# Kernel tuning notes

Hardware: AMD Instinct MI355X
Metric: run time of the kernel (lower is better)

The kernel has to match this reference:

```python
"""Hybrid decoder trunk with parallel head groups (Hymba-style integration).

Each layer: x -> RMSNorm -> ONE combined input projection whose columns are
partitioned between two head groups that read the same normalised input:
  * HGRN2 group (4 heads, state 128x128): gated linear recurrence with state
    expansion, f = lb + (1-lb) sigmoid(W_f x), S_t = diag(f_t) S_{t-1} + (1-f_t) i_t^T,
    o_t = S_t^T q_t, evaluated chunkwise (lax.scan over chunks of 64).
  * Differential-attention group (4 heads): two rotary softmax maps per head,
    (softmax(Q1K1^T) - lambda softmax(Q2K2^T)) V, swept in 128-query blocks.
Each group output is normalised per head, multiplied by a SiLU gate path of the
group width (Mamba-style widening; for HGRN2 this gate is its output gate), then
the groups are concatenated and passed through ONE output projection and added
to the residual. A final RMSNorm is applied after the stack.

Input : x (BATCH, SEQ, D_MODEL) float32
Output: (BATCH, SEQ, D_MODEL)
"""
import math
import jax, jax.numpy as jnp
from jax import lax
import numpy as np

D_MODEL = 1024
BATCH = 1
SEQ = 16384
DEPTH = 1

D_MIX = D_MODEL
D_HGRN = D_MIX // 2
D_DIFF = D_MIX - D_HGRN
HGRN_EXPAND = 128
HGRN_HEADS = D_HGRN // HGRN_EXPAND
HGRN_DK = HGRN_EXPAND
HGRN_DV = D_HGRN // HGRN_HEADS
HGRN_CHUNK = 64
DIFF_HEADS = 4
DIFF_VDIM = D_DIFF // DIFF_HEADS
DIFF_QKDIM = DIFF_VDIM // 2
Q_BLOCK = 128
ROPE_THETA = 10000.0
NORM_EPS = 1e-6
SUBLN_EPS = 1e-5
LAMBDA_STD = 0.1
SPLIT_WIDTHS = (D_HGRN, D_HGRN, D_HGRN, D_HGRN,
                D_DIFF, D_DIFF, D_DIFF, D_DIFF)
D_IN = sum(SPLIT_WIDTHS)
SPLIT_POINTS = tuple(int(v) for v in np.cumsum(SPLIT_WIDTHS)[:-1])


def rmsnorm(x, w, eps=NORM_EPS):
    xf = x.astype(jnp.float32)
    y = xf * lax.rsqrt(jnp.mean(xf * xf, axis=-1, keepdims=True) + eps)
    return (y * w.astype(jnp.float32)).astype(x.dtype)


def rope_tables(T):
    half = DIFF_QKDIM // 2
    inv_freq = 1.0 / (ROPE_THETA ** (jnp.arange(half, dtype=jnp.float32) / half))
    ang = jnp.arange(T, dtype=jnp.float32)[:, None] * inv_freq[None, :]
    return jnp.cos(ang), jnp.sin(ang)


def apply_rope(t, cos, sin):
    c = cos[:, None, None, :].astype(t.dtype)
    s = sin[:, None, None, :].astype(t.dtype)
    t1, t2 = jnp.split(t, 2, axis=-1)
    return jnp.concatenate([t1 * c - t2 * s, t2 * c + t1 * s], axis=-1)


def hgrn2_mixer(q, f_pre, i, lb):
    """q, f_pre, i: (B, T, D_HGRN); lb: (D_HGRN,) lower bound. Returns (B, T, H, DV) f32."""
    B, T, _ = q.shape
    N = T // HGRN_CHUNK
    f = lb + (1.0 - lb) * jax.nn.sigmoid(f_pre.astype(jnp.float32))
    k = 1.0 - f
    g = jnp.log(f)

    def heads(t, d):
        return t.astype(jnp.float32).reshape(B, N, HGRN_CHUNK, HGRN_HEADS, d).transpose(1, 0, 3, 2, 4)

    qc, kc, gc = heads(q, HGRN_DK), heads(k, HGRN_DK), heads(g, HGRN_DK)
    vc = heads(i, HGRN_DV)
    bc = jnp.cumsum(gc, axis=3)
    causal = jnp.tril(jnp.ones((HGRN_CHUNK, HGRN_CHUNK), dtype=bool))[None, None, :, :, None]

    def step(S, inp):
        q_, k_, v_, b_ = inp
        inter = jnp.einsum('bhcd,bhde->bhce', q_ * jnp.exp(b_), S)
        diff = b_[:, :, :, None, :] - b_[:, :, None, :, :]
        decay = jnp.where(causal, jnp.exp(jnp.where(causal, diff, 0.0)), 0.0)
        A = jnp.einsum('bhtd,bhsd,bhtsd->bhts', q_, k_, decay)
        intra = jnp.einsum('bhts,bhse->bhte', A, v_)
        b_last = b_[:, :, -1, :]
        S_new = jnp.exp(b_last)[..., None] * S + jnp.einsum(
            'bhsd,bhse->bhde', k_ * jnp.exp(b_last[:, :, None, :] - b_), v_)
        return S_new, inter + intra

    S0 = jnp.zeros((B, HGRN_HEADS, HGRN_DK, HGRN_DV), jnp.float32)
    _, ys = lax.scan(step, S0, (qc, kc, vc, bc))
    return ys.transpose(1, 0, 3, 2, 4).reshape(B, T, HGRN_HEADS, HGRN_DV)


def diff_attention(q, k, v, lam):
    """q, k: (B, H, 2, T, dh) rotary-encoded; v: (B, H, T, 2dh); lam scalar f32.
    Returns (B, T, H, 2dh)."""
    B, H, _, T, dh = q.shape
    NB = T // Q_BLOCK
    scale = dh ** -0.5
    q_blocks = q.reshape(B, H, 2, NB, Q_BLOCK, dh).transpose(3, 0, 1, 2, 4, 5)
    q_pos = jnp.arange(T).reshape(NB, Q_BLOCK)
    k_pos = jnp.arange(T)

    def attend(args):
        qb, qp = args
        s = jnp.einsum('bhcqd,bhckd->bhcqk', qb, k).astype(jnp.float32) * scale
        s = jnp.where((qp[:, None] >= k_pos[None, :])[None, None, None], s, -jnp.inf)
        p = jax.nn.softmax(s, axis=-1)
        w = p[:, :, 0] - lam * p[:, :, 1]
        return jnp.einsum('bhqk,bhke->bhqe', w.astype(v.dtype), v)

    o = lax.map(attend, (q_blocks, q_pos))
    return o.transpose(1, 0, 3, 2, 4).reshape(B, T, H, DIFF_VDIM)


def setup_inputs(seed: int = 0) -> dict:
    key = jax.random.key(seed)
    ks = jax.random.split(key, 12)
    f32 = jnp.float32
    x = jax.random.normal(ks[0], (BATCH, SEQ, D_MODEL), f32)
    norm_w = 1.0 + 0.02 * jax.random.normal(ks[1], (DEPTH, D_MODEL), f32)
    w_in = jax.random.normal(ks[2], (DEPTH, D_MODEL, D_IN), f32) * D_MODEL ** -0.5
    hgrn_lb_logits = 0.1 * jax.random.normal(ks[3], (DEPTH + 1, D_HGRN), f32)
    hgrn_norm_w = 1.0 + 0.02 * jax.random.normal(ks[4], (DEPTH, HGRN_DV), f32)
    diff_lambda_q1 = LAMBDA_STD * jax.random.normal(ks[5], (DEPTH, DIFF_QKDIM), f32)
    diff_lambda_k1 = LAMBDA_STD * jax.random.normal(ks[6], (DEPTH, DIFF_QKDIM), f32)
    diff_lambda_q2 = LAMBDA_STD * jax.random.normal(ks[7], (DEPTH, DIFF_QKDIM), f32)
    diff_lambda_k2 = LAMBDA_STD * jax.random.normal(ks[8], (DEPTH, DIFF_QKDIM), f32)
    diff_norm_w = 1.0 + 0.02 * jax.random.normal(ks[9], (DEPTH, DIFF_VDIM), f32)
    w_out = jax.random.normal(ks[10], (DEPTH, D_MIX, D_MODEL), f32) * (D_MIX * 2 * DEPTH) ** -0.5
    final_norm_w = 1.0 + 0.02 * jax.random.normal(ks[11], (D_MODEL,), f32)
    return {"x": x, "norm_w": norm_w, "w_in": w_in, "hgrn_lb_logits": hgrn_lb_logits,
            "hgrn_norm_w": hgrn_norm_w, "diff_lambda_q1": diff_lambda_q1,
            "diff_lambda_k1": diff_lambda_k1, "diff_lambda_q2": diff_lambda_q2,
            "diff_lambda_k2": diff_lambda_k2, "diff_norm_w": diff_norm_w,
            "w_out": w_out, "final_norm_w": final_norm_w}


def reference(x, norm_w, w_in, hgrn_lb_logits, hgrn_norm_w, diff_lambda_q1, diff_lambda_k1,
              diff_lambda_q2, diff_lambda_k2, diff_norm_w, w_out, final_norm_w):
    B, T, _ = x.shape
    cos, sin = rope_tables(T)
    lb_all = jnp.cumsum(jax.nn.softmax(hgrn_lb_logits.astype(jnp.float32), axis=0), axis=0)
    for l in range(DEPTH):
        h = rmsnorm(x, norm_w[l])
        proj = h @ w_in[l].astype(h.dtype)
        hq, hf, hi, hg, dq, dk, dv, dg = jnp.split(proj, SPLIT_POINTS, axis=-1)

        ho = hgrn2_mixer(hq, hf, hi, lb_all[l])
        ho = rmsnorm(ho, hgrn_norm_w[l]).reshape(B, T, D_HGRN)
        ho = ho.astype(x.dtype) * jax.nn.silu(hg)

        qd = apply_rope(dq.reshape(B, T, DIFF_HEADS, 2, DIFF_QKDIM), cos, sin).transpose(0, 2, 3, 1, 4)
        kd = apply_rope(dk.reshape(B, T, DIFF_HEADS, 2, DIFF_QKDIM), cos, sin).transpose(0, 2, 3, 1, 4)
        vd = dv.reshape(B, T, DIFF_HEADS, DIFF_VDIM).transpose(0, 2, 1, 3)
        lambda_init = 0.8 - 0.6 * math.exp(-0.3 * l)
        lam = (jnp.exp(jnp.sum(diff_lambda_q1[l].astype(jnp.float32) * diff_lambda_k1[l].astype(jnp.float32)))
               - jnp.exp(jnp.sum(diff_lambda_q2[l].astype(jnp.float32) * diff_lambda_k2[l].astype(jnp.float32)))
               + lambda_init)
        do = diff_attention(qd, kd, vd, lam)
        do = rmsnorm(do, diff_norm_w[l], SUBLN_EPS) * (1.0 - lambda_init)
        do = do.reshape(B, T, D_DIFF).astype(x.dtype) * jax.nn.silu(dg)

        mix = jnp.concatenate([ho, do], axis=-1)
        x = x + mix @ w_out[l].astype(mix.dtype)
    return rmsnorm(x, final_norm_w)
```

## Files before the change

### kernel.hip

```cpp
#include <hip/hip_runtime.h>
#include <cstdio>
#include <cstdint>

typedef unsigned short bf16_t;
typedef float f32x4 __attribute__((ext_vector_type(4)));
typedef float f32x2 __attribute__((ext_vector_type(2)));
typedef unsigned u32x4 __attribute__((ext_vector_type(4)));
typedef unsigned u32x2 __attribute__((ext_vector_type(2)));
typedef __bf16 bf16x2_t __attribute__((ext_vector_type(2)));

constexpr int T = 16384, DM = 1024, DIN = 4096, DH = 512;
constexpr int NH = 4, HD = 128;
constexpr float NORM_EPS = 1e-6f, SUBLN_EPS = 1e-5f;
constexpr float LAMBDA_INIT = 0.2f;
constexpr float QSCALE = 0.125f * 1.4426950408889634f;

constexpr size_t MiB = 1u << 20;
constexpr size_t WS_CTL = 0;
constexpr size_t WS_COS = 1 * MiB, WS_SIN = 3 * MiB;
constexpr size_t WS_WOUT = 5 * MiB;
constexpr size_t WS_WIN = 8 * MiB;
constexpr size_t WS_XN = 16 * MiB;
constexpr size_t WS_MIX = 16 * MiB;
constexpr size_t WS_HQ = 48 * MiB;
constexpr size_t WS_G = 64 * MiB;
constexpr size_t WS_HI = 96 * MiB;
constexpr size_t WS_HG = 112 * MiB;
constexpr size_t WS_DQ = 128 * MiB;
constexpr size_t WS_DK = 144 * MiB;
constexpr size_t WS_DV = 160 * MiB;
constexpr size_t WS_DG = 176 * MiB;
constexpr size_t WS_US = 192 * MiB;
constexpr size_t WS_BS = 208 * MiB;
constexpr size_t WS_OTMP = 210 * MiB;
constexpr int CT_LAM = 16;
constexpr int CT_LB = 1024;
constexpr int CT_ROWSQ = 16384;

struct Params {
    const float* x; const float* norm_w; const float* w_in; const float* lb_logits; const float* hgrn_norm_w;
    const float* lq1; const float* lk1; const float* lq2; const float* lk2; const float* diff_norm_w; const float* w_out; const float* final_norm_w;
    float* out; unsigned char* ws;
};

__device__ __forceinline__ float bf2f(bf16_t h) { return __uint_as_float((unsigned)h << 16); }
__device__ __forceinline__ unsigned pk2(float lo, float hi) { f32x2 v = {lo, hi}; bf16x2_t b = __builtin_convertvector(v, bf16x2_t); return __builtin_bit_cast(unsigned, b); }
__device__ __forceinline__ bf16_t f2bf(float f) { return (bf16_t)(pk2(f, 0.f) & 0xffffu); }
__device__ __forceinline__ float wave_sum(float v) {
#pragma unroll
    for (int o = 1; o < 64; o <<= 1) v += __shfl_xor(v, o);
    return v;
}
__device__ __forceinline__ float sigmoidf_(float v) { return 1.0f / (1.0f + __expf(-v)); }
__device__ __forceinline__ float siluf_(float v) { return v / (1.0f + __expf(-v)); }

__host__ __device__ __forceinline__ int win_orig_col(int np) {
    if (np < 2048 || np >= 3072) return np;
    const int base = np & ~63, p = np & 63;
    return base + (p >> 1) + 32 * (p & 1);
}

__device__ __forceinline__ void epi8(const Params& P, int type, int t, int c, const float* v) {
    unsigned char* ws = P.ws;
    const size_t off = (size_t)t * DH + c;
    if (type == 1) {
        const float* lb = (const float*)(ws + WS_CTL) + CT_LB + c;
        float g[8];
#pragma unroll
        for (int j = 0; j < 8; ++j) { const float l = lb[j]; const float f = l + (1.0f - l) * sigmoidf_(v[j]); g[j] = __logf(f); }
        float* G = (float*)(ws + WS_G) + off;
        *(f32x4*)G = (f32x4){g[0], g[1], g[2], g[3]}; *(f32x4*)(G + 4) = (f32x4){g[4], g[5], g[6], g[7]};
        return;
    }
    float o[8];
    size_t base;
    if (type == 3 || type == 7) {
#pragma unroll
        for (int j = 0; j < 8; ++j) o[j] = siluf_(v[j]);
        base = (type == 3) ? WS_HG : WS_DG;
    } else if (type == 4 || type == 5) {
        const int i0 = (c & 63) >> 1;
        const f32x4 cs = *(const f32x4*)((const float*)(ws + WS_COS) + (size_t)t * 32 + i0);
        const f32x4 sn = *(const f32x4*)((const float*)(ws + WS_SIN) + (size_t)t * 32 + i0);
        const float sc = (type == 4) ? QSCALE : 1.0f;
#pragma unroll
        for (int j = 0; j < 4; ++j) { const float x1 = v[2 * j], x2 = v[2 * j + 1];
            o[2 * j] = (x1 * cs[j] - x2 * sn[j]) * sc; o[2 * j + 1] = (x2 * cs[j] + x1 * sn[j]) * sc; }
        base = (type == 4) ? WS_DQ : WS_DK;
    } else {
#pragma unroll
        for (int j = 0; j < 8; ++j) o[j] = v[j];
        base = (type == 0) ? WS_HQ : (type == 2) ? WS_HI : WS_DV;
    }
    u32x4 w = {pk2(o[0], o[1]), pk2(o[2], o[3]), pk2(o[4], o[5]), pk2(o[6], o[7])};
    *(u32x4*)((bf16_t*)(ws + base) + off) = w;
}

__device__ __forceinline__ void prologue_phase(const Params& P, int bid, int nblk, float* scr  ) {
    const int tid = threadIdx.x, lane = tid & 63, wave = tid >> 6, nwv = blockDim.x >> 6;
    const int gw = bid * nwv + wave, NGW = nblk * nwv;
    unsigned char* ws = P.ws;
    if (bid == 0 && wave == 0) {
        float a = P.lq1[lane] * P.lk1[lane], b = P.lq2[lane] * P.lk2[lane];
        a = wave_sum(a); b = wave_sum(b);
        if (lane == 0) ((float*)(ws + WS_CTL))[CT_LAM] = __expf(a) - __expf(b) + LAMBDA_INIT;
    }
    if (bid == 0) {
        for (int c = tid; c < DH; c += blockDim.x) { const float l0 = P.lb_logits[c], l1 = P.lb_logits[DH + c]; ((float*)(ws + WS_CTL))[CT_LB + c] = 1.0f / (1.0f + __expf(l1 - l0)); }
    }
    for (int idx = bid * blockDim.x + tid; idx < T * 32; idx += nblk * blockDim.x) {
        const int t = idx >> 5, i = idx & 31;
        const float invf = 1.0f / exp2f((float)i * (13.287712379549449f / 32.0f));
        const float ang = (float)t * invf;
        const double rev = (double)ang * 0.15915494309189535;
        const float fr = (float)(rev - __builtin_rint(rev));
        ((float*)(ws + WS_COS))[idx] = __builtin_amdgcn_cosf(fr);
        ((float*)(ws + WS_SIN))[idx] = __builtin_amdgcn_sinf(fr);
    }
    float* s = scr + wave * (64 * 33);
    constexpr int I_IN = (DM / 64) * (DIN / 32), I_OUT = (DM / 64) * (DM / 32);
    for (int it = gw; it < I_IN + I_OUT; it += NGW) {
        const bool isin = it < I_IN; const int r = isin ? it : it - I_IN;
        const float* W = isin ? P.w_in : P.w_out; const int N = isin ? DIN : DM;
        bf16_t* WT = (bf16_t*)(ws + (isin ? WS_WIN : WS_WOUT));
        const int nblkn = N / 32, kb = r / nblkn, nb = r % nblkn, k0 = 64 * kb, n0 = 32 * nb;
        const int ncol = isin ? win_orig_col(n0 + (lane & 31)) : n0 + (lane & 31);
#pragma unroll 8
        for (int i = 0; i < 32; ++i) { const int kk = 2 * i + (lane >> 5); s[kk * 33 + (lane & 31)] = W[(size_t)(k0 + kk) * N + ncol]; }
        __builtin_amdgcn_wave_barrier(); asm volatile("s_waitcnt lgkmcnt(0)" ::: "memory");
        const int c = lane & 7;
#pragma unroll
        for (int j = 0; j < 4; ++j) { const int n = (lane >> 3) + 8 * j; const float* q = s + (8 * c) * 33 + n;
            u32x4 o; o.x = pk2(q[0 * 33], q[1 * 33]); o.y = pk2(q[2 * 33], q[3 * 33]); o.z = pk2(q[4 * 33], q[5 * 33]); o.w = pk2(q[6 * 33], q[7 * 33]);
            *(u32x4*)(WT + (size_t)(n0 + n) * DM + k0 + 8 * c) = o; }
        __builtin_amdgcn_wave_barrier(); asm volatile("s_waitcnt lgkmcnt(0)" ::: "memory");
    }
    for (int m = gw; m < T; m += NGW) {
        const f32x4* xr = (const f32x4*)(P.x + (size_t)m * DM) + lane; const f32x4* wr = (const f32x4*)P.norm_w + lane;
        f32x4 v[4]; float ss = 0.f;
#pragma unroll
        for (int j = 0; j < 4; ++j) { v[j] = xr[64 * j]; ss += (v[j].x * v[j].x + v[j].y * v[j].y) + (v[j].z * v[j].z + v[j].w * v[j].w); }
        const float rstd = 1.0f / sqrtf(wave_sum(ss) * (1.0f / DM) + NORM_EPS);
        u32x2* o8 = (u32x2*)((bf16_t*)(ws + WS_XN) + (size_t)m * DM) + lane;
#pragma unroll
        for (int j = 0; j < 4; ++j) { const f32x4 w = wr[64 * j]; u32x2 o; o.x = pk2(v[j].x * rstd * w.x, v[j].y * rstd * w.y); o.y = pk2(v[j].z * rstd * w.z, v[j].w * rstd * w.w); o8[64 * j] = o; }
    }
}

__global__ void __launch_bounds__(512) k_prologue(Params P) {
    __shared__ float scr[8 * 64 * 33];
    prologue_phase(P, blockIdx.x, gridDim.x, scr);
}

__global__ void __launch_bounds__(256) k_naive_gemm_in(Params P) {
    __shared__ float As[64][33], Bs[64][33];
    const bf16_t* A = (const bf16_t*)(P.ws + WS_XN); const bf16_t* B = (const bf16_t*)(P.ws + WS_WIN);
    const int tid = threadIdx.x, ty = tid >> 3, tx = tid & 7, m0 = blockIdx.y * 64, n0 = blockIdx.x * 64;
    float acc[2][8] = {};
    const int lr = tid >> 2, lk = (tid & 3) * 8;
    for (int k0 = 0; k0 < DM; k0 += 32) {
        const u32x4 a = *(const u32x4*)(A + (size_t)(m0 + lr) * DM + k0 + lk), b = *(const u32x4*)(B + (size_t)(n0 + lr) * DM + k0 + lk);
#pragma unroll
        for (int j = 0; j < 4; ++j) { As[lr][lk + 2 * j] = __uint_as_float(a[j] << 16); As[lr][lk + 2 * j + 1] = __uint_as_float(a[j] & 0xffff0000u);
            Bs[lr][lk + 2 * j] = __uint_as_float(b[j] << 16); Bs[lr][lk + 2 * j + 1] = __uint_as_float(b[j] & 0xffff0000u); }
        __syncthreads();
#pragma unroll 8
        for (int k = 0; k < 32; ++k) { const float a0 = As[2 * ty][k], a1 = As[2 * ty + 1][k];
#pragma unroll
            for (int j = 0; j < 8; ++j) { const float bv = Bs[8 * tx + j][k]; acc[0][j] += a0 * bv; acc[1][j] += a1 * bv; } }
        __syncthreads();
    }
    const int nc = n0 + 8 * tx, type = nc >> 9, c = nc & 511;
    epi8(P, type, m0 + 2 * ty, c, acc[0]); epi8(P, type, m0 + 2 * ty + 1, c, acc[1]);
}

__global__ void __launch_bounds__(128) k_naive_hgrn(Params P) {
    __shared__ float qs[32][128], fs[32][128];
    const int h = blockIdx.x, e = threadIdx.x;
    const bf16_t* HQ = (const bf16_t*)(P.ws + WS_HQ); const float* G = (const float*)(P.ws + WS_G); const bf16_t* HI = (const bf16_t*)(P.ws + WS_HI);
    float* OT = (float*)(P.ws + WS_OTMP);
    float S[128];
#pragma unroll
    for (int d = 0; d < 128; ++d) S[d] = 0.f;
    for (int t0 = 0; t0 < T; t0 += 32) {
        for (int i = 0; i < 32; ++i) { qs[i][e] = bf2f(HQ[(size_t)(t0 + i) * DH + h * HD + e]); fs[i][e] = __expf(G[(size_t)(t0 + i) * DH + h * HD + e]); }
        __syncthreads();
        for (int i = 0; i < 32; ++i) {
            const float v = bf2f(HI[(size_t)(t0 + i) * DH + h * HD + e]); float o = 0.f;
#pragma unroll
            for (int d = 0; d < 128; ++d) { const float f = fs[i][d]; S[d] = f * S[d] + (1.0f - f) * v; o += qs[i][d] * S[d]; }
            OT[(size_t)(t0 + i) * DH + h * HD + e] = o;
        }
        __syncthreads();
    }
}
__global__ void __launch_bounds__(256) k_naive_hgrn_norm(Params P) {
    const int lane = threadIdx.x & 63, gw = (blockIdx.x * blockDim.x + threadIdx.x) >> 6, ngw = (gridDim.x * blockDim.x) >> 6;
    const float* OT = (const float*)(P.ws + WS_OTMP); const bf16_t* HG = (const bf16_t*)(P.ws + WS_HG); bf16_t* MIX = (bf16_t*)(P.ws + WS_MIX);
    for (int r = gw; r < T * NH; r += ngw) {
        const int t = r >> 2, h = r & 3; const size_t off = (size_t)t * DH + h * HD + 2 * lane;
        const float a = OT[off], b = OT[off + 1];
        const float rs = 1.0f / sqrtf(wave_sum(a * a + b * b) * (1.0f / HD) + NORM_EPS);
        const float y0 = a * rs * P.hgrn_norm_w[2 * lane] * bf2f(HG[off]), y1 = b * rs * P.hgrn_norm_w[2 * lane + 1] * bf2f(HG[off + 1]);
        *(unsigned*)(MIX + (size_t)t * DM + h * HD + 2 * lane) = pk2(y0, y1);
    }
}

__global__ void __launch_bounds__(256) k_naive_attn(Params P) {
    __shared__ float Kt[32][128], Vt[32][128];
    const int tid = threadIdx.x, tl = tid >> 2, vq = tid & 3, h = blockIdx.y, t0 = (gridDim.x - 1 - blockIdx.x) * 64, t = t0 + tl;
    const bf16_t* DQ = (const bf16_t*)(P.ws + WS_DQ); const bf16_t* DK = (const bf16_t*)(P.ws + WS_DK); const bf16_t* DV = (const bf16_t*)(P.ws + WS_DV);
    const bf16_t* DG = (const bf16_t*)(P.ws + WS_DG); bf16_t* MIX = (bf16_t*)(P.ws + WS_MIX);
    const float lam = ((const float*)(P.ws + WS_CTL))[CT_LAM];
    float q1[64], q2[64], o1[32], o2[32];
#pragma unroll
    for (int d = 0; d < 64; ++d) { q1[d] = bf2f(DQ[(size_t)t * DH + h * HD + d]); q2[d] = bf2f(DQ[(size_t)t * DH + h * HD + 64 + d]); }
#pragma unroll
    for (int j = 0; j < 32; ++j) { o1[j] = 0.f; o2[j] = 0.f; }
    float m1 = -1e30f, m2 = -1e30f, l1 = 0.f, l2 = 0.f;
    const int nt = (t0 + 64) / 32;
    for (int kt = 0; kt < nt; ++kt) {
        const int s0 = kt * 32;
        for (int i = tid; i < 32 * 128; i += 256) { const int r = i >> 7, c = i & 127; Kt[r][c] = bf2f(DK[(size_t)(s0 + r) * DH + h * HD + c]); Vt[r][c] = bf2f(DV[(size_t)(s0 + r) * DH + h * HD + c]); }
        __syncthreads();
        for (int s = 0; s < 32; ++s) {
            if (s0 + s <= t) {
                float a = 0.f, b = 0.f;
#pragma unroll
                for (int d = 0; d < 64; ++d) { a += q1[d] * Kt[s][d]; b += q2[d] * Kt[s][64 + d]; }
                { const float mn = fmaxf(m1, a), al = exp2f(m1 - mn), p = exp2f(a - mn); l1 = l1 * al + p; m1 = mn;
#pragma unroll
                  for (int j = 0; j < 32; ++j) o1[j] = o1[j] * al + p * Vt[s][vq * 32 + j]; }
                { const float mn = fmaxf(m2, b), al = exp2f(m2 - mn), p = exp2f(b - mn); l2 = l2 * al + p; m2 = mn;
#pragma unroll
                  for (int j = 0; j < 32; ++j) o2[j] = o2[j] * al + p * Vt[s][vq * 32 + j]; }
            }
        }
        __syncthreads();
    }
    const float i1 = 1.0f / l1, i2 = lam / l2; float ss = 0.f;
#pragma unroll
    for (int j = 0; j < 32; ++j) { o1[j] = o1[j] * i1 - o2[j] * i2; ss += o1[j] * o1[j]; }
    ss += __shfl_xor(ss, 1); ss += __shfl_xor(ss, 2);
    const float rs = (1.0f - LAMBDA_INIT) / sqrtf(ss * (1.0f / HD) + SUBLN_EPS);
#pragma unroll
    for (int j = 0; j < 32; j += 2) {
        const int c = vq * 32 + j;
        const float y0 = o1[j] * rs * P.diff_norm_w[c] * bf2f(DG[(size_t)t * DH + h * HD + c]), y1 = o1[j + 1] * rs * P.diff_norm_w[c + 1] * bf2f(DG[(size_t)t * DH + h * HD + c + 1]);
        *(unsigned*)(MIX + (size_t)t * DM + DH + h * HD + c) = pk2(y0, y1);
    }
}

__global__ void __launch_bounds__(256) k_naive_gemm_out(Params P) {
    __shared__ float As[64][33], Bs[32][65];
    const bf16_t* A = (const bf16_t*)(P.ws + WS_MIX);
    const int tid = threadIdx.x, ty = tid >> 3, tx = tid & 7, m0 = blockIdx.y * 64, n0 = blockIdx.x * 64;
    float acc[2][8] = {};
    const int lr = tid >> 2, lk = (tid & 3) * 8;
    for (int k0 = 0; k0 < DM; k0 += 32) {
        const u32x4 a = *(const u32x4*)(A + (size_t)(m0 + lr) * DM + k0 + lk);
#pragma unroll
        for (int j = 0; j < 4; ++j) { As[lr][lk + 2 * j] = __uint_as_float(a[j] << 16); As[lr][lk + 2 * j + 1] = __uint_as_float(a[j] & 0xffff0000u); }
        for (int i = tid; i < 32 * 64; i += 256) { const int kk = i >> 6, nn = i & 63; Bs[kk][nn] = P.w_out[(size_t)(k0 + kk) * DM + n0 + nn]; }
        __syncthreads();
#pragma unroll 8
        for (int k = 0; k < 32; ++k) { const float a0 = As[2 * ty][k], a1 = As[2 * ty + 1][k];
#pragma unroll
            for (int j = 0; j < 8; ++j) { const float bv = Bs[k][8 * tx + j]; acc[0][j] += a0 * bv; acc[1][j] += a1 * bv; } }
        __syncthreads();
    }
#pragma unroll
    for (int r = 0; r < 2; ++r) { const size_t off = (size_t)(m0 + 2 * ty + r) * DM + n0 + 8 * tx;
#pragma unroll
        for (int j = 0; j < 8; ++j) P.out[off + j] = P.x[off + j] + acc[r][j]; }
}
__global__ void __launch_bounds__(256) k_final_norm(Params P) {
    const int lane = threadIdx.x & 63, gw = (blockIdx.x * blockDim.x + threadIdx.x) >> 6, ngw = (gridDim.x * blockDim.x) >> 6;
    for (int m = gw; m < T; m += ngw) {
        f32x4* yr = (f32x4*)(P.out + (size_t)m * DM) + lane; const f32x4* wr = (const f32x4*)P.final_norm_w + lane;
        f32x4 v[4]; float ss = 0.f;
#pragma unroll
        for (int j = 0; j < 4; ++j) { v[j] = yr[64 * j]; ss += (v[j].x * v[j].x + v[j].y * v[j].y) + (v[j].z * v[j].z + v[j].w * v[j].w); }
        const float rstd = 1.0f / sqrtf(wave_sum(ss) * (1.0f / DM) + NORM_EPS);
#pragma unroll
        for (int j = 0; j < 4; ++j) { const f32x4 w = wr[64 * j]; yr[64 * j] = (f32x4){v[j].x * rstd * w.x, v[j].y * rstd * w.y, v[j].z * rstd * w.z, v[j].w * rstd * w.w}; }
    }
}


namespace pg8 {
#define PG8_LAS __attribute__((address_space(3)))
typedef short bf16x8 __attribute__((ext_vector_type(8)));
constexpr int BM = 256, BK = 64, HALF = 128, HTB = HALF * BK * 2  , STAGE_BYTES = 8 * HTB, NXCD = 8, WGM = 8;
__host__ __device__ __forceinline__ int lds_byte(int r, int c) { const int st = (r >> 4) * 2 + (c >> 5), rr = r & 15, cc = c & 31, ob = rr * 64 + cc * 2; return st * 1024 + (ob ^ (((ob >> 9) & 1) << 5)); }
__host__ __device__ __forceinline__ void stage_rc(int b, int& R, int& C) { const int st = b / 1024, sb = b % 1024, swz = sb ^ (((sb >> 9) & 1) << 5); R = (st >> 1) * 16 + swz / 64; C = (st & 1) * 32 + (swz % 64) / 2; }
__host__ __device__ __forceinline__ int perm32(int rho) { const int n = rho >> 4, i = rho & 15; return 8 * (i >> 2) + 4 * n + (i & 3); }
struct Unit { int pm, pn; };
struct Gemm { const bf16_t* A; const bf16_t* Bt; int M, N, K; };
struct StaticOrder {
    int nM, nN, nwg, G, c;
    __host__ __device__ void init(int M, int N, int G_, int c_) { nM = M / BM; nN = N / BM; nwg = nM * nN; G = G_; c = c_; }
    __host__ __device__ bool next(int i, Unit& u) const {
        const long L = (long)i * G + c; if (L >= nwg) return false;
        int wgid = (int)L; { const int q = nwg / NXCD, r = nwg % NXCD, xcd = wgid % NXCD, off = wgid / NXCD; wgid = (xcd < r ? xcd * (q + 1) : r * (q + 1) + (xcd - r) * q) + off; }
        const int nig = WGM * nN, gid = wgid / nig, fm = gid * WGM, gsz = (nM - fm) < WGM ? (nM - fm) : WGM;
        u.pm = fm + ((wgid % nig) % gsz); u.pn = (wgid % nig) / gsz; return true;
    }
    __device__ __forceinline__ void a_ready(const Unit&) const {}
    __device__ __forceinline__ void done(const Unit&) const {}
};
template <class Epi, class Sched, bool ALIGN_EPI = false, bool SP2 = false>
__device__ __forceinline__ void gemm_phase(PG8_LAS unsigned char* lds, const Gemm g, const Sched& S, const Epi& E) {
    const int tid = threadIdx.x, wid = __builtin_amdgcn_readfirstlane(tid >> 6), lane = tid & 63, wr = wid >> 2, wc = wid & 3, fr = lane & 15, fq = lane >> 4;
    const int K = g.K, nt = K / BK;
    unsigned voffA[2], voffB[2];
#pragma unroll
    for (int i = 0; i < 2; ++i) { int R, C; stage_rc(tid * 16 + i * 8192, R, C); const int Rb = Epi::PERM ? ((R & ~31) + perm32(R & 31)) : R;
        voffA[i] = (unsigned)(R * K + C) * 2u; voffB[i] = (unsigned)(Rb * K + C) * 2u; }
    const size_t kstep = (size_t)(BK * 2);
    const size_t hstep = (size_t)HALF * K * 2;
    const size_t tstep = 2 * hstep;
    const unsigned ldsw = (unsigned)wid * 1024u;
    const int aoff = lds_byte(wr * 64 + fr, fq * 8), boff = lds_byte(wc * 32 + fr, fq * 8);
#define PG8_SA(b, h) (((b) * 2 + (h)) * HTB)
#define PG8_SB(b, h) ((4 + (b) * 2 + (h)) * HTB)
#define PG8_STAGE(bufoff, gbase, voff) do { _Pragma("unroll") for (int _i = 0; _i < 2; ++_i) \
        __builtin_amdgcn_global_load_lds((const unsigned*)((const char*)(gbase) + (voff)[_i]), (PG8_LAS unsigned*)(lds + (bufoff) + ldsw + _i * 8192), 16, 0, 0); } while (0)
#define PG8_LDA(dst, b, h) do { _Pragma("unroll") for (int m = 0; m < 4; ++m) _Pragma("unroll") for (int k = 0; k < 2; ++k) dst[m][k] = *(const PG8_LAS bf16x8*)(lds + PG8_SA(b, h) + aoff + m * 2048 + k * 1024); } while (0)
#define PG8_LDB(dst, b, h) do { _Pragma("unroll") for (int n = 0; n < 2; ++n) _Pragma("unroll") for (int k = 0; k < 2; ++k) dst[n][k] = *(const PG8_LAS bf16x8*)(lds + PG8_SB(b, h) + boff + n * 2048 + k * 1024); } while (0)
#define PG8_MMA(ai, bj, At, Bt) do { __builtin_amdgcn_s_setprio(1); _Pragma("unroll") for (int m = 0; m < 4; ++m) _Pragma("unroll") for (int n = 0; n < 2; ++n) _Pragma("unroll") for (int k = 0; k < 2; ++k) \
        acc[ai][bj][m][n] = __builtin_amdgcn_mfma_f32_16x16x32_bf16(Bt[n][k], At[m][k], acc[ai][bj][m][n], 0, 0, 0); __builtin_amdgcn_s_setprio(0); } while (0)
#define PG8_WAIT_V(n) asm volatile("s_waitcnt vmcnt(" #n ")" ::: "memory")
#define PG8_WAIT_L(n) asm volatile("s_waitcnt lgkmcnt(" #n ")" ::: "memory")
#define PG8_BAR __builtin_amdgcn_s_barrier()
#define PG8_SCHED __builtin_amdgcn_sched_barrier(0)
    Unit cur, nxt; int ui = 0;
    if (!S.next(0, cur)) return;
    f32x4 acc[2][2][4][2];
#pragma unroll
    for (int a = 0; a < 2; ++a)
#pragma unroll
        for (int b = 0; b < 2; ++b)
#pragma unroll
            for (int m = 0; m < 4; ++m)
#pragma unroll
                for (int n = 0; n < 2; ++n) acc[a][b][m][n] = (f32x4){0.f, 0.f, 0.f, 0.f};
    bf16x8 At[4][2], B0[2][2], B1[2][2];
    const char* cA = (const char*)g.A + (size_t)cur.pm * tstep; const char* cB = (const char*)g.Bt + (size_t)cur.pn * tstep;
    S.a_ready(cur);
    if constexpr (SP2) {
        PG8_STAGE(PG8_SB(0, 0), cB, voffB); PG8_STAGE(PG8_SB(0, 1), cB + hstep, voffB); PG8_STAGE(PG8_SA(0, 0), cA, voffA); PG8_STAGE(PG8_SA(0, 1), cA + hstep, voffA);
        if (wr == 1) PG8_BAR;
        PG8_WAIT_V(2); PG8_BAR;
        PG8_STAGE(PG8_SB(1, 0), cB + kstep, voffB); PG8_STAGE(PG8_SA(1, 0), cA + kstep, voffA); PG8_STAGE(PG8_SB(1, 1), cB + hstep + kstep, voffB);
        PG8_WAIT_V(6); PG8_BAR;
    } else {
        PG8_STAGE(PG8_SB(0, 0), cB, voffB); PG8_STAGE(PG8_SA(0, 0), cA, voffA); PG8_STAGE(PG8_SB(0, 1), cB + hstep, voffB); PG8_STAGE(PG8_SA(0, 1), cA + hstep, voffA);
        if (wr == 1) PG8_BAR;
        PG8_WAIT_V(4); PG8_BAR;
        PG8_STAGE(PG8_SB(1, 0), cB + kstep, voffB); PG8_STAGE(PG8_SA(1, 0), cA + kstep, voffA); PG8_STAGE(PG8_SB(1, 1), cB + hstep + kstep, voffB);
        PG8_WAIT_V(6); PG8_BAR;
    }
    for (;;) {
        const bool has_next = S.next(ui + 1, nxt);
        const char* nA = has_next ? (const char*)g.A + (size_t)nxt.pm * tstep : cA; const char* nB = has_next ? (const char*)g.Bt + (size_t)nxt.pn * tstep : cB;
        for (int t = 0; t < nt; t += 2) {
            const bool last = (t == nt - 2);
            const char* a1 = cA + (size_t)(t + 1) * kstep;
            const char* a2 = last ? nA : cA + (size_t)(t + 2) * kstep; const char* b2 = last ? nB : cB + (size_t)(t + 2) * kstep;
            const char* a3 = a2 + kstep; const char* b3 = b2 + kstep;
            if (last && has_next) S.a_ready(nxt);
            if constexpr (SP2) {
            PG8_LDB(B0, 0, 0); PG8_LDB(B1, 0, 1); PG8_SCHED; PG8_LDA(At, 0, 0); PG8_STAGE(PG8_SA(1, 1), a1 + hstep, voffA);
            PG8_WAIT_V(8); PG8_WAIT_L(0); PG8_BAR; PG8_MMA(0, 0, At, B0); PG8_MMA(0, 1, At, B1); PG8_BAR; PG8_SCHED;
            PG8_LDA(At, 0, 1); PG8_STAGE(PG8_SB(0, 0), b2, voffB); PG8_STAGE(PG8_SB(0, 1), b2 + hstep, voffB); PG8_STAGE(PG8_SA(0, 0), a2, voffA);
            PG8_WAIT_V(8); PG8_WAIT_L(0); PG8_BAR; PG8_MMA(1, 0, At, B0); PG8_MMA(1, 1, At, B1); PG8_BAR; PG8_SCHED;
            PG8_LDB(B0, 1, 0); PG8_LDB(B1, 1, 1); PG8_SCHED; PG8_LDA(At, 1, 0); PG8_STAGE(PG8_SA(0, 1), a2 + hstep, voffA);
            PG8_WAIT_V(8); PG8_WAIT_L(0); PG8_BAR; PG8_MMA(0, 0, At, B0); PG8_MMA(0, 1, At, B1); PG8_BAR; PG8_SCHED;
            PG8_LDA(At, 1, 1); PG8_STAGE(PG8_SB(1, 0), b3, voffB); PG8_STAGE(PG8_SB(1, 1), b3 + hstep, voffB); PG8_STAGE(PG8_SA(1, 0), a3, voffA);
            PG8_WAIT_V(8); PG8_WAIT_L(0); PG8_BAR; PG8_MMA(1, 0, At, B0); PG8_MMA(1, 1, At, B1); PG8_BAR; PG8_SCHED;
            } else {
            PG8_LDB(B0, 0, 0); PG8_SCHED; PG8_LDA(At, 0, 0); PG8_STAGE(PG8_SA(1, 1), a1 + hstep, voffA);
            PG8_WAIT_L(8); PG8_BAR; PG8_WAIT_L(0); PG8_MMA(0, 0, At, B0); PG8_BAR; PG8_SCHED;
            PG8_LDB(B1, 0, 1); PG8_STAGE(PG8_SB(0, 0), b2, voffB);
            PG8_BAR; PG8_WAIT_L(0); PG8_MMA(0, 1, At, B1); PG8_BAR;
            PG8_LDA(At, 0, 1); PG8_STAGE(PG8_SA(0, 0), a2, voffA);
            PG8_BAR; PG8_WAIT_L(0); PG8_MMA(1, 0, At, B0); PG8_BAR; PG8_SCHED;
            PG8_STAGE(PG8_SB(0, 1), b2 + hstep, voffB);
            PG8_WAIT_V(6); PG8_BAR; PG8_MMA(1, 1, At, B1); PG8_BAR;
            PG8_LDB(B0, 1, 0); PG8_SCHED; PG8_LDA(At, 1, 0); PG8_STAGE(PG8_SA(0, 1), a2 + hstep, voffA);
            PG8_WAIT_L(8); PG8_BAR; PG8_WAIT_L(0); PG8_MMA(0, 0, At, B0); PG8_BAR; PG8_SCHED;
            PG8_LDB(B1, 1, 1); PG8_STAGE(PG8_SB(1, 0), b3, voffB);
            PG8_BAR; PG8_WAIT_L(0); PG8_MMA(0, 1, At, B1); PG8_BAR;
            PG8_LDA(At, 1, 1); PG8_STAGE(PG8_SA(1, 0), a3, voffA);
            PG8_BAR; PG8_WAIT_L(0); PG8_MMA(1, 0, At, B0); PG8_BAR; PG8_SCHED;
            PG8_STAGE(PG8_SB(1, 1), b3 + hstep, voffB);
            PG8_WAIT_V(6); PG8_BAR; PG8_MMA(1, 1, At, B1); PG8_BAR;
            }
        }
        if constexpr (ALIGN_EPI) { if (wr == 0) PG8_BAR; }
        if constexpr (!Epi::AFTER_DRAIN) { E(acc, cur, wr, wc, fr, fq); S.done(cur); }
        if (!has_next) break;
#pragma unroll
        for (int a = 0; a < 2; ++a)
#pragma unroll
            for (int b = 0; b < 2; ++b)
#pragma unroll
                for (int m = 0; m < 4; ++m)
#pragma unroll
                    for (int n = 0; n < 2; ++n) acc[a][b][m][n] = (f32x4){0.f, 0.f, 0.f, 0.f};
        cur = nxt; cA = nA; cB = nB; ++ui;
        if constexpr (ALIGN_EPI) { if (wr == 1) PG8_BAR; }
    }
    PG8_WAIT_V(0);
    if constexpr (!ALIGN_EPI) { if (wr == 0) PG8_BAR; }
    PG8_BAR;
    if constexpr (Epi::AFTER_DRAIN) { E.fused(acc, cur, wr, wc, fr, fq, lds, wid, lane); S.done(cur); }
#undef PG8_SA
#undef PG8_SB
#undef PG8_STAGE
#undef PG8_LDA
#undef PG8_LDB
#undef PG8_MMA
#undef PG8_WAIT_V
#undef PG8_WAIT_L
#undef PG8_BAR
#undef PG8_SCHED
}
}

struct EpiIn {
    static constexpr bool PERM = true, AFTER_DRAIN = false;
    Params P;
    template <int TYPE> __device__ __forceinline__ void run(const f32x4 (&acc)[2][2][4][2], const pg8::Unit& u, int wr, int wc, int fr, int fq) const {
        const int row0 = u.pm * pg8::BM + wr * 64 + fr, c0 = (u.pn & 1) * 256 + wc * 32 + 8 * fq;
#pragma unroll
        for (int ai = 0; ai < 2; ++ai)
#pragma unroll
            for (int m = 0; m < 4; ++m)
#pragma unroll
                for (int bj = 0; bj < 2; ++bj) {
                    const f32x4 v0 = acc[ai][bj][m][0], v1 = acc[ai][bj][m][1];
                    const float v[8] = {v0[0], v0[1], v0[2], v0[3], v1[0], v1[1], v1[2], v1[3]};
                    epi8(P, TYPE, row0 + ai * pg8::HALF + m * 16, c0 + bj * pg8::HALF, v);
                }
    }
    __device__ __forceinline__ void operator()(const f32x4 (&acc)[2][2][4][2], const pg8::Unit& u, int wr, int wc, int fr, int fq) const {
        switch (u.pn >> 1) {
            case 0: run<0>(acc, u, wr, wc, fr, fq); break; case 1: run<1>(acc, u, wr, wc, fr, fq); break;
            case 2: run<2>(acc, u, wr, wc, fr, fq); break; case 3: run<3>(acc, u, wr, wc, fr, fq); break;
            case 4: run<4>(acc, u, wr, wc, fr, fq); break; case 5: run<5>(acc, u, wr, wc, fr, fq); break;
            case 6: run<6>(acc, u, wr, wc, fr, fq); break; default: run<7>(acc, u, wr, wc, fr, fq); break;
        }
    }
};
struct EpiOut {
    static constexpr bool PERM = false, AFTER_DRAIN = false;
    Params P;
    __device__ __forceinline__ void operator()(const f32x4 (&acc)[2][2][4][2], const pg8::Unit& u, int wr, int wc, int fr, int fq) const {
        float* rowsq = (float*)(P.ws + WS_CTL) + CT_ROWSQ;
        const int col0 = u.pn * pg8::BM + wc * 32 + 4 * fq;
#pragma unroll
        for (int ai = 0; ai < 2; ++ai)
#pragma unroll
            for (int m = 0; m < 4; ++m) {
                const int r = u.pm * pg8::BM + ai * pg8::HALF + wr * 64 + m * 16 + fr; const size_t off = (size_t)r * DM + col0; float ss = 0.f;
#pragma unroll
                for (int bj = 0; bj < 2; ++bj)
#pragma unroll
                    for (int n = 0; n < 2; ++n) { const f32x4 xv = *(const f32x4*)(P.x + off + bj * pg8::HALF + n * 16); const f32x4 y = xv + acc[ai][bj][m][n];
                        ss += (y[0] * y[0] + y[1] * y[1]) + (y[2] * y[2] + y[3] * y[3]); *(f32x4*)(P.out + off + bj * pg8::HALF + n * 16) = y; }
                ss += __shfl_xor(ss, 16); ss += __shfl_xor(ss, 32);
                if (fq == 0) atomicAdd(rowsq + r, ss);
            }
    }
};

namespace att {
typedef short bf16x8 __attribute__((ext_vector_type(8)));
typedef short s16x4 __attribute__((ext_vector_type(4)));
typedef float f32x16 __attribute__((ext_vector_type(16)));
constexpr int QBLK = 32, KVBLK = 64, QB = 128;
constexpr int SHM_V = KVBLK * 128 * 2, SHM_K = KVBLK * 128 * 2;
constexpr int OFF_V = 0, OFF_K = 2 * SHM_V, OFF_WS = 2 * SHM_V + 2 * SHM_K, OFF_X = OFF_WS + 8 * 64 * 4, LDS_BYTES = OFF_X + 4 * 4096 * 4;
constexpr float THR = 8.f;
#define KSWZ(row, colB) ((row) * 256 + ((colB) ^ (((row) & 7) << 4)))
#define SBAR() __builtin_amdgcn_sched_barrier(0)
__device__ __forceinline__ int v_st(int k, int c) { const int kk = (k & ~0xC) | ((k & 4) << 1) | ((k & 8) >> 1); return ((kk >> 3) * 4 + (c >> 5)) * 512 + ((kk & 7) * 32 + (c & 31)) * 2; }
__device__ __forceinline__ int v_rd_base(int lane) { return ((lane & 3) << 3) | (((lane >> 2) & 3) << 6) | (((lane >> 4) & 1) << 5) | (((lane >> 5) & 1) << 8); }
constexpr int v_rd_off(int d0, int ks, int half) { return d0 * 512 + ks * 4096 + half * 2048; }
__device__ __forceinline__ int crow(int r, int hi) { return (r & 3) + 8 * (r >> 2) + 4 * hi; }
__device__ __forceinline__ unsigned cvtpk(float lo, float hi) { unsigned r; asm volatile("v_cvt_pk_bf16_f32 %0, %1, %2" : "=v"(r) : "v"(lo), "v"(hi)); return r; }
__device__ __forceinline__ void mask_tile(f32x16& p0, f32x16& p1, int dq) {
    const float NEG = -__builtin_inff();
#pragma unroll
    for (int r = 0; r < 16; ++r) { const int c = (r & 3) + 8 * (r >> 2); if (dq - c < 0) p0[r] = NEG; if (dq - c - 32 < 0) p1[r] = NEG; }
}
__device__ __forceinline__ void partialSM(f32x16& p0, f32x16& p1, float& m_reg, float& mn, float& alpha) {
    float pmax = p0[0];
#pragma unroll
    for (int r = 1; r < 16; ++r) pmax = fmaxf(pmax, p0[r]);
#pragma unroll
    for (int r = 0; r < 16; ++r) pmax = fmaxf(pmax, p1[r]);
    { auto rr = __builtin_amdgcn_permlane32_swap(__float_as_uint(pmax), __float_as_uint(pmax), false, false);
      pmax = fmaxf(__uint_as_float(rr[0]), __uint_as_float(rr[1])); }
    if (__builtin_expect(__all((pmax - m_reg) <= THR), 1)) { mn = m_reg; alpha = 1.f; }
    else { mn = fmaxf(m_reg, pmax); alpha = __builtin_amdgcn_exp2f(m_reg - mn); m_reg = mn; }
#pragma unroll
    for (int r = 0; r < 16; ++r) p0[r] = p0[r] - mn;
#pragma unroll
    for (int r = 0; r < 16; ++r) p1[r] = p1[r] - mn;
#pragma unroll
    for (int r = 0; r < 16; ++r) p0[r] = __builtin_amdgcn_exp2f(p0[r]);
}
__device__ __forceinline__ void finishSM(f32x16& p0, f32x16& p1, float alpha, float& l_reg, bf16x8& pa0, bf16x8& pa1, bf16x8& pa2, bf16x8& pa3) {
#pragma unroll
    for (int r = 0; r < 16; ++r) p1[r] = __builtin_amdgcn_exp2f(p1[r]);
    float ps = 0;
#pragma unroll
    for (int r = 0; r < 16; ++r) ps += p0[r];
#pragma unroll
    for (int r = 0; r < 16; ++r) ps += p1[r];
    { auto rr = __builtin_amdgcn_permlane32_swap(__float_as_uint(ps), __float_as_uint(ps), false, false);
      ps = __uint_as_float(rr[0]) + __uint_as_float(rr[1]); }
    l_reg = l_reg * alpha + ps;
#define PK4(P, B_, OUT) do { unsigned a0 = cvtpk(P[B_+0], P[B_+1]), a1 = cvtpk(P[B_+2], P[B_+3]);                          \
        unsigned b0 = cvtpk(P[B_+4], P[B_+5]), b1 = cvtpk(P[B_+6], P[B_+7]);                                             \
        auto r0 = __builtin_amdgcn_permlane32_swap(a0, b0, false, false); auto r1 = __builtin_amdgcn_permlane32_swap(a1, b1, false, false); \
        u32x4 w = {r0[0], r1[0], r0[1], r1[1]}; OUT = *reinterpret_cast<bf16x8*>(&w); } while (0)
    PK4(p0, 0, pa0); PK4(p0, 8, pa1); PK4(p1, 0, pa2); PK4(p1, 8, pa3);
#undef PK4
}
template <int KB>
__device__ __forceinline__ void qkt(f32x16& p0, f32x16& p1, const char* K_lds, int r32, int hi, int comp, const bf16x8* qr) {
    p0 = f32x16{}; p1 = f32x16{};
    const char* kb[4];
#pragma unroll
    for (int dd = 0; dd < 4; ++dd) kb[dd] = K_lds + KB * SHM_K + KSWZ(r32, (dd * 16 + hi * 8) * 2) + comp * 128;
#pragma unroll
    for (int d0 = 0; d0 < 4; ++d0) { const char* a = kb[d0];
        bf16x8 b0 = *reinterpret_cast<const bf16x8*>(a);
        bf16x8 b1 = *reinterpret_cast<const bf16x8*>(a + 32 * 256);
        p0 = __builtin_amdgcn_mfma_f32_32x32x16_bf16(b0, qr[d0], p0, 0, 0, 0);
        p1 = __builtin_amdgcn_mfma_f32_32x32x16_bf16(b1, qr[d0], p1, 0, 0, 0); }
}
template <int VB>
__device__ __forceinline__ void pv_tile(f32x16* o, int vb0, bf16x8 pa0, bf16x8 pa1, bf16x8 pa2, bf16x8 pa3) {
#define TRRD(dst, off) asm volatile("ds_read_b64_tr_b16 %0, %1 offset:%2" : "=&v"(dst) : "v"(vb0), "i"(off) : "memory")
#define PV_D0(d0) do { s16x4 l0, l1, l2, l3, h0, h1, h2, h3; constexpr int b_ = VB * SHM_V + v_rd_off(d0, 0, 0);   \
        TRRD(l0, b_); TRRD(h0, b_ + 2048); TRRD(l1, b_ + 4096); TRRD(h1, b_ + 6144); TRRD(l2, b_ + 8192); TRRD(h2, b_ + 10240); TRRD(l3, b_ + 12288); TRRD(h3, b_ + 14336); \
        asm volatile("s_waitcnt lgkmcnt(0)" ::: "memory"); SBAR();   \
        o[d0] = __builtin_amdgcn_mfma_f32_32x32x16_bf16(pa0, (bf16x8){l0[0], l0[1], l0[2], l0[3], h0[0], h0[1], h0[2], h0[3]}, o[d0], 0, 0, 0);   \
        o[d0] = __builtin_amdgcn_mfma_f32_32x32x16_bf16(pa1, (bf16x8){l1[0], l1[1], l1[2], l1[3], h1[0], h1[1], h1[2], h1[3]}, o[d0], 0, 0, 0);   \
        o[d0] = __builtin_amdgcn_mfma_f32_32x32x16_bf16(pa2, (bf16x8){l2[0], l2[1], l2[2], l2[3], h2[0], h2[1], h2[2], h2[3]}, o[d0], 0, 0, 0);   \
        o[d0] = __builtin_amdgcn_mfma_f32_32x32x16_bf16(pa3, (bf16x8){l3[0], l3[1], l3[2], l3[3], h3[0], h3[1], h3[2], h3[3]}, o[d0], 0, 0, 0); } while (0)
    PV_D0(0); PV_D0(1); PV_D0(2); PV_D0(3);
#undef PV_D0
#undef TRRD
}

__device__ __forceinline__ void attn_unit(const Params& P, int h, int qb, char* lds) {
    const int tid = threadIdx.x, wid = __builtin_amdgcn_readfirstlane(tid >> 6), lane = tid & 63, r32 = lane & 31, hi = lane >> 5;
    const int comp = wid >> 2, wq = wid & 3;
    const int q0 = qb * QB, NT = 2 * qb + 2;
    const int qlo = q0 + wq * QBLK, qm = qlo + r32 - 4 * hi;
    const bf16_t* DQ = (const bf16_t*)(P.ws + WS_DQ); const bf16_t* Kh = (const bf16_t*)(P.ws + WS_DK) + h * HD; const bf16_t* Vh = (const bf16_t*)(P.ws + WS_DV) + h * HD;
    char* V_lds = lds + OFF_V; char* K_lds = lds + OFF_K;
    float* ws = (float*)(lds + OFF_WS) + wid * 64; float* li_l = ws; float* al_l = ws + 32;
    float m_reg = -1e30f, l_reg = 0; f32x16 o[4] = {};
    const int sr = tid >> 4, sc = (tid & 15) * 8, vst0 = v_st(sr, sc), vst1 = v_st(32 + sr, sc), kws = KSWZ(sr, sc * 2);
    const int vb0 = (int)(uintptr_t)V_lds + v_rd_base(lane);
    bf16x8 qr[4];
#pragma unroll
    for (int d0 = 0; d0 < 4; ++d0) qr[d0] = *(const bf16x8*)(DQ + (size_t)(qlo + r32) * DH + h * HD + comp * 64 + d0 * 16 + hi * 8);
    bf16x8 st_v0, st_v1, st_k0, st_k1;
#define ROWP(p, k0, rr) ((p) + (size_t)((k0) + (rr)) * DH + sc)
#define VMW() asm volatile("s_waitcnt vmcnt(0)" ::: "memory")
#define SLOAD(k0) do { st_v0 = *(const bf16x8*)ROWP(Vh, k0, sr); st_v1 = *(const bf16x8*)ROWP(Vh, k0, 32 + sr); st_k0 = *(const bf16x8*)ROWP(Kh, k0, sr); st_k1 = *(const bf16x8*)ROWP(Kh, k0, 32 + sr); } while (0)
#define SWRITE(bf) do { *(bf16x8*)(V_lds + (bf) * SHM_V + vst0) = st_v0; *(bf16x8*)(V_lds + (bf) * SHM_V + vst1) = st_v1; \
                        *(bf16x8*)(K_lds + (bf) * SHM_K + kws) = st_k0; *(bf16x8*)(K_lds + (bf) * SHM_K + kws + 32 * 256) = st_k1; } while (0)
#define RESC(a) do { if (__any((a) < 1.f)) { if (hi == 0) al_l[r32] = (a); asm volatile("s_waitcnt lgkmcnt(0)" ::: "memory");              \
                     _Pragma("unroll") for (int d_ = 0; d_ < 4; ++d_) _Pragma("unroll") for (int r = 0; r < 16; ++r) o[d_][r] *= al_l[crow(r, hi)]; } } while (0)
#define KBASE(t) ((t) * KVBLK)
#define MASKT(P0_, P1_, t) do { const int kb_ = KBASE(t); if (kb_ + KVBLK - 1 > qlo) mask_tile(P0_, P1_, qm - kb_); } while (0)
    f32x16 pA0, pA1, pB0, pB1; float mnA, mnB, alA, alB; bf16x8 pa0, pa1, pa2, pa3;
    SLOAD(KBASE(0)); VMW(); SWRITE(0); SBAR();
    SLOAD(KBASE(1));
    __syncthreads();
    SBAR(); qkt<0>(pA0, pA1, K_lds, r32, hi, comp, qr);
    MASKT(pA0, pA1, 0); partialSM(pA0, pA1, m_reg, mnA, alA);
    VMW(); SWRITE(1);
    __syncthreads();
#define HALF_STEP(PX0, PX1, mnX, alX, PY0, PY1, alY, t, KB, VB, SB) do {                                                      \
        SBAR(); qkt<KB>(PX0, PX1, K_lds, r32, hi, comp, qr);                                                                  \
        finishSM(PY0, PY1, alY, l_reg, pa0, pa1, pa2, pa3); SBAR();                                                           \
        if ((t) + 1 < NT) { SLOAD(KBASE((t) + 1)); SBAR(); }                                                                  \
        pv_tile<VB>(o, vb0, pa0, pa1, pa2, pa3); MASKT(PX0, PX1, (t)); partialSM(PX0, PX1, m_reg, mnX, alX);                  \
        __syncthreads();                                                                                                      \
        if ((t) + 1 < NT) { VMW(); SWRITE(SB); }                                                                              \
        RESC(alX); __syncthreads(); } while (0)
    for (int t = 1; t + 1 < NT; t += 2) {
        HALF_STEP(pB0, pB1, mnB, alB, pA0, pA1, alA, t, 1, 0, 0);
        HALF_STEP(pA0, pA1, mnA, alA, pB0, pB1, alB, t + 1, 0, 1, 1);
    }
    SBAR(); qkt<1>(pB0, pB1, K_lds, r32, hi, comp, qr); SBAR();
    finishSM(pA0, pA1, alA, l_reg, pa0, pa1, pa2, pa3); SBAR();
    pv_tile<0>(o, vb0, pa0, pa1, pa2, pa3);
    MASKT(pB0, pB1, NT - 1); partialSM(pB0, pB1, m_reg, mnB, alB); RESC(alB);
    finishSM(pB0, pB1, alB, l_reg, pa0, pa1, pa2, pa3); SBAR(); pv_tile<1>(o, vb0, pa0, pa1, pa2, pa3);
    if (hi == 0) li_l[r32] = l_reg; asm volatile("s_waitcnt lgkmcnt(0)" ::: "memory");
    float rli[16];
#pragma unroll
    for (int r = 0; r < 16; ++r) rli[r] = __builtin_amdgcn_rcpf(li_l[crow(r, hi)]);
    float* X = (float*)(lds + OFF_X) + wq * 4096;
    if (comp == 1) {
        const float lam = ((const float*)(P.ws + WS_CTL))[CT_LAM];
#pragma unroll
        for (int d0 = 0; d0 < 4; ++d0)
#pragma unroll
            for (int r = 0; r < 16; ++r) X[(d0 * 16 + r) * 64 + lane] = o[d0][r] * rli[r] * lam;
    }
    __syncthreads();
    if (comp == 0) {
        float ss[16];
#pragma unroll
        for (int r = 0; r < 16; ++r) { float s = 0.f;
#pragma unroll
            for (int d0 = 0; d0 < 4; ++d0) { const float v = o[d0][r] * rli[r] - X[(d0 * 16 + r) * 64 + lane]; o[d0][r] = v; s += v * v; }
            ss[r] = s; }
#pragma unroll
        for (int r = 0; r < 16; ++r) { float s = ss[r]; s += __shfl_xor(s, 1); s += __shfl_xor(s, 2); s += __shfl_xor(s, 4); s += __shfl_xor(s, 8); s += __shfl_xor(s, 16);
            ss[r] = (1.0f - LAMBDA_INIT) / sqrtf(s * (1.0f / HD) + SUBLN_EPS); }
        const bf16_t* DG = (const bf16_t*)(P.ws + WS_DG) + h * HD; bf16_t* MIX = (bf16_t*)(P.ws + WS_MIX) + DH + h * HD;
        float nw[4];
#pragma unroll
        for (int d0 = 0; d0 < 4; ++d0) nw[d0] = P.diff_norm_w[d0 * 32 + r32];
#pragma unroll
        for (int r = 0; r < 16; ++r) { const int t = qlo + crow(r, hi);
#pragma unroll
            for (int d0 = 0; d0 < 4; ++d0) { const int d = d0 * 32 + r32;
                const float y = o[d0][r] * ss[r] * nw[d0] * bf2f(DG[(size_t)t * DH + d]);
                const float yn = __shfl_xor(y, 1);
                if ((r32 & 1) == 0) *(unsigned*)(MIX + (size_t)t * DM + d) = pk2(y, yn); } }
    }
    __syncthreads();
#undef ROWP
#undef VMW
#undef SLOAD
#undef SWRITE
#undef RESC
#undef KBASE
#undef MASKT
#undef HALF_STEP
}
__device__ __forceinline__ void attn_phase(const Params& P, int vcu, int nblk, char* lds) {
    for (int it = vcu; it < 256; it += nblk) { const int h = it >> 6, j = it & 63; attn_unit(P, h, 127 - j, lds); attn_unit(P, h, j, lds); }
}
#undef KSWZ
#undef SBAR
}

namespace hg {
typedef short bf16x8 __attribute__((ext_vector_type(8)));
typedef short s16x4 __attribute__((ext_vector_type(4)));
typedef float f32x16 __attribute__((ext_vector_type(16)));
typedef __attribute__((address_space(3))) unsigned char lds_u8;
constexpr int RS_Q = 272, RS_T = 320, RS_P = 144, RS_O = 528;
constexpr int OFF_QT = 0, OFF_KT = 17408, OFF_OO = 0, OFF_KH = 34816, OFF_VV = 55296, OFF_ST = 75776, OFF_PP = 110592, OFF_GT = 119808, OFF_BM = 123904, OFF_BL = 124416, LDS_BYTES = 124928;
__device__ __forceinline__ int crow(int r, int hi) { return (r & 3) + 8 * (r >> 2) + 4 * hi; }
__device__ __forceinline__ bf16x8 ld128(const lds_u8* p) { return *(const __attribute__((address_space(3))) bf16x8*)p; }
typedef short v4i16_t __attribute__((ext_vector_type(4)));
__device__ __forceinline__ s16x4 vtr(const lds_u8* p) { return __builtin_bit_cast(s16x4, __builtin_amdgcn_ds_read_tr16_b64_v4i16((__attribute__((address_space(3))) v4i16_t*)p)); }
__device__ __forceinline__ bf16x8 tr_frag(const lds_u8* base, int RS, int kbase, int nbase, int lane) {
    const lds_u8* p = base + (kbase + 8 * (lane >> 5) + ((lane & 15) >> 2)) * RS + (nbase + 16 * ((lane >> 4) & 1) + 4 * (lane & 3)) * 2;
    const s16x4 lo = vtr(p), hi = vtr(p + 4 * RS);
    return (bf16x8){lo[0], lo[1], lo[2], lo[3], hi[0], hi[1], hi[2], hi[3]};
}
#define MFMA32(a, b, c) __builtin_amdgcn_mfma_f32_32x32x16_bf16((a), (b), (c), 0, 0, 0)

template <bool FULL>
__device__ __forceinline__ void chunk_prep(const Params& P, int h, int tc, lds_u8* lds, float& bs0, float& bs1) {
    const int tid = threadIdx.x, d2 = tid & 63, rg = tid >> 6;
    const float* Gp = (const float*)(P.ws + WS_G) + (size_t)(tc + 8 * rg) * DH + h * HD + 2 * d2;
    const bf16_t* Qp = (const bf16_t*)(P.ws + WS_HQ) + (size_t)(tc + 8 * rg) * DH + h * HD + 2 * d2;
    const bf16_t* Vp = (const bf16_t*)(P.ws + WS_HI) + (size_t)(tc + (tid >> 4)) * DH + h * HD + (tid & 15) * 8;
    f32x2 g[8]; unsigned qraw[8];
#pragma unroll
    for (int i = 0; i < 8; ++i) { g[i] = *(const f32x2*)(Gp + (size_t)i * DH); if (FULL) qraw[i] = *(const unsigned*)(Qp + (size_t)i * DH); }
    const u32x4 va = *(const u32x4*)Vp, vb = *(const u32x4*)(Vp + (size_t)32 * DH);
    f32x2 cs[8]; float c0 = 0.f, c1 = 0.f;
#pragma unroll
    for (int i = 0; i < 8; ++i) { c0 += g[i].x; c1 += g[i].y; cs[i] = (f32x2){c0, c1}; }
    __attribute__((address_space(3))) float* GT = (__attribute__((address_space(3))) float*)(lds + OFF_GT);
    *(__attribute__((address_space(3))) f32x2*)(GT + rg * 128 + 2 * d2) = (f32x2){c0, c1};
    *(__attribute__((address_space(3))) u32x4*)(lds + OFF_VV + (tid >> 4) * RS_T + (tid & 15) * 16) = va;
    *(__attribute__((address_space(3))) u32x4*)(lds + OFF_VV + ((tid >> 4) + 32) * RS_T + (tid & 15) * 16) = vb;
    __syncthreads();
    float p0 = 0.f, p1 = 0.f, m0 = 0.f, m1 = 0.f, t0 = 0.f, t1 = 0.f;
#pragma unroll
    for (int j = 0; j < 8; ++j) { const f32x2 t = *(__attribute__((address_space(3))) f32x2*)(GT + j * 128 + 2 * d2);
        if (j < rg) { p0 += t.x; p1 += t.y; } if (j < 4) { m0 += t.x; m1 += t.y; } t0 += t.x; t1 += t.y; }
    if (rg == 0) { *(__attribute__((address_space(3))) f32x2*)(lds + OFF_BM + d2 * 8) = (f32x2){m0, m1}; *(__attribute__((address_space(3))) f32x2*)(lds + OFF_BL + d2 * 8) = (f32x2){t0, t1}; }
    bs0 += t0; bs1 += t1;
#pragma unroll
    for (int i = 0; i < 8; ++i) {
        const int row = 8 * rg + i; const float b0 = p0 + cs[i].x, b1 = p1 + cs[i].y;
        const float k0 = 1.0f - __expf(g[i].x), k1 = 1.0f - __expf(g[i].y);
        *(__attribute__((address_space(3))) unsigned*)(lds + OFF_KH + row * RS_T + d2 * 4) = pk2(k0 * __expf(t0 - b0), k1 * __expf(t1 - b1));
        if (FULL) {
            const float q0 = __uint_as_float(qraw[i] << 16), q1 = __uint_as_float(qraw[i] & 0xffff0000u);
            *(__attribute__((address_space(3))) unsigned*)(lds + OFF_QT + row * RS_Q + d2 * 4) = pk2(q0 * __expf(b0 - m0), q1 * __expf(b1 - m1));
            *(__attribute__((address_space(3))) unsigned*)(lds + OFF_KT + row * RS_Q + d2 * 4) = pk2(k0 * __expf(m0 - b0), k1 * __expf(m1 - b1));
        }
    }
    __syncthreads();
}
__device__ __forceinline__ void state_update(lds_u8* lds, f32x16 (&S)[2], int w, int lane) {
    const int db = w >> 1, hi = lane >> 5;
    const __attribute__((address_space(3))) float* BL = (const __attribute__((address_space(3))) float*)(lds + OFF_BL);
#pragma unroll
    for (int g4 = 0; g4 < 4; ++g4) { const f32x4 bl = *(const __attribute__((address_space(3))) f32x4*)(BL + 32 * db + 8 * g4 + 4 * hi);
#pragma unroll
        for (int q = 0; q < 4; ++q) { const float f = __expf(bl[q]); S[0][4 * g4 + q] *= f; S[1][4 * g4 + q] *= f; } }
#pragma unroll
    for (int ks = 0; ks < 4; ++ks) {
        const bf16x8 a = tr_frag(lds + OFF_KH, RS_T, 16 * ks, 32 * db, lane);
        const bf16x8 b0 = tr_frag(lds + OFF_VV, RS_T, 16 * ks, 32 * (2 * (w & 1)), lane), b1 = tr_frag(lds + OFF_VV, RS_T, 16 * ks, 32 * (2 * (w & 1) + 1), lane);
        S[0] = MFMA32(a, b0, S[0]); S[1] = MFMA32(a, b1, S[1]);
    }
}
__device__ __forceinline__ float* us_ptr(const Params& P, int sc, int h, int w, int j, int lane) {
    return (float*)(P.ws + WS_US) + ((size_t)(sc * NH + h) * HD + 32 * (w >> 1)) * HD + 32 * (2 * (w & 1) + j) + (lane & 31);
}
__device__ __forceinline__ void local_item(const Params& P, int sc, int h, lds_u8* lds) {
    const int tid = threadIdx.x, w = __builtin_amdgcn_readfirstlane(tid >> 6), lane = tid & 63, hi = lane >> 5;
    f32x16 S[2] = {}; float bs0 = 0.f, bs1 = 0.f;
    for (int c = 0; c < 4; ++c) {
        chunk_prep<false>(P, h, sc * 256 + c * 64, lds, bs0, bs1);
        state_update(lds, S, w, lane);
        __syncthreads();
    }
#pragma unroll
    for (int j = 0; j < 2; ++j) { float* up = us_ptr(P, sc, h, w, j, lane);
#pragma unroll
        for (int r = 0; r < 16; ++r) up[(size_t)crow(r, hi) * HD] = S[j][r]; }
    if (tid < 64) *(f32x2*)((float*)(P.ws + WS_BS) + (size_t)(sc * NH + h) * HD + 2 * tid) = (f32x2){bs0, bs1};
}
__device__ __forceinline__ void local_phase(const Params& P, int vcu, int nblk, lds_u8* lds) { for (int it = vcu; it < 256; it += nblk) local_item(P, it >> 2, it & 3, lds); }
__device__ __forceinline__ void scan_phase(const Params& P, int bid, int nblk) {
    const int tid = threadIdx.x; if (tid >= 256) return;
    float* US = (float*)(P.ws + WS_US); const float* BS = (const float*)(P.ws + WS_BS);
    for (int i = bid * 256 + tid; i < NH * HD * HD; i += nblk * 256) {
        const int hd = i >> 7; float s = 0.f;
        for (int sc0 = 0; sc0 < 64; sc0 += 8) {
            float u[8], a[8];
#pragma unroll
            for (int k = 0; k < 8; ++k) { u[k] = US[(size_t)(sc0 + k) * (NH * HD * HD) + i]; a[k] = BS[(size_t)(sc0 + k) * (NH * HD) + hd]; }
#pragma unroll
            for (int k = 0; k < 8; ++k) { US[(size_t)(sc0 + k) * (NH * HD * HD) + i] = s; s = __expf(a[k]) * s + u[k]; }
        }
    }
}
__device__ __forceinline__ void out_item(const Params& P, int sc, int h, lds_u8* lds) {
    const int tid = threadIdx.x, w = __builtin_amdgcn_readfirstlane(tid >> 6), lane = tid & 63, r32 = lane & 31, hi = lane >> 5;
    f32x16 S[2]; float bs0 = 0.f, bs1 = 0.f;
#pragma unroll
    for (int j = 0; j < 2; ++j) { const float* up = us_ptr(P, sc, h, w, j, lane);
#pragma unroll
        for (int r = 0; r < 16; ++r) S[j][r] = up[(size_t)crow(r, hi) * HD]; }
    const int tb = w >> 2, eb = w & 3, db = w >> 1;
    for (int c = 0; c < 4; ++c) {
        const int tc = sc * 256 + c * 64;
        chunk_prep<true>(P, h, tc, lds, bs0, bs1);
        { const __attribute__((address_space(3))) float* BM = (const __attribute__((address_space(3))) float*)(lds + OFF_BM);
#pragma unroll
          for (int g4 = 0; g4 < 4; ++g4) { const int d0 = 32 * db + 8 * g4 + 4 * hi; const f32x4 bm = *(const __attribute__((address_space(3))) f32x4*)(BM + d0);
              const float f0 = __expf(bm[0]), f1 = __expf(bm[1]), f2 = __expf(bm[2]), f3 = __expf(bm[3]);
#pragma unroll
              for (int j = 0; j < 2; ++j) { const int e = 32 * (2 * (w & 1) + j) + r32;
                  *(__attribute__((address_space(3))) u32x2*)(lds + OFF_ST + e * RS_Q + d0 * 2) = (u32x2){pk2(S[j][4 * g4] * f0, S[j][4 * g4 + 1] * f1), pk2(S[j][4 * g4 + 2] * f2, S[j][4 * g4 + 3] * f3)}; } } }
        if (w < 3) {
            const int sb = (w == 2) ? 1 : 0, tb2 = (w >= 1) ? 1 : 0; f32x16 acc = {};
#pragma unroll
            for (int ks = 0; ks < 8; ++ks) { const bf16x8 a = ld128(lds + OFF_KT + (32 * sb + r32) * RS_Q + (16 * ks + 8 * hi) * 2), b = ld128(lds + OFF_QT + (32 * tb2 + r32) * RS_Q + (16 * ks + 8 * hi) * 2);
                acc = MFMA32(a, b, acc); }
            const int t = 32 * tb2 + r32;
#pragma unroll
            for (int g4 = 0; g4 < 4; ++g4) { const int s0 = 32 * sb + 8 * g4 + 4 * hi; float v[4];
#pragma unroll
                for (int q = 0; q < 4; ++q) v[q] = (s0 + q <= t) ? acc[4 * g4 + q] : 0.f;
                *(__attribute__((address_space(3))) u32x2*)(lds + OFF_PP + t * RS_P + s0 * 2) = (u32x2){pk2(v[0], v[1]), pk2(v[2], v[3])}; }
        }
        __syncthreads();
        f32x16 o = {};
#pragma unroll
        for (int ks = 0; ks < 8; ++ks) { const bf16x8 a = ld128(lds + OFF_QT + (32 * tb + r32) * RS_Q + (16 * ks + 8 * hi) * 2), b = ld128(lds + OFF_ST + (32 * eb + r32) * RS_Q + (16 * ks + 8 * hi) * 2);
            o = MFMA32(a, b, o); }
#pragma unroll
        for (int ks = 0; ks < 4; ++ks) if (ks < 2 * (tb + 1)) { const bf16x8 a = ld128(lds + OFF_PP + (32 * tb + r32) * RS_P + (16 * ks + 8 * hi) * 2), b = tr_frag(lds + OFF_VV, RS_T, 16 * ks, 32 * eb, lane);
            o = MFMA32(a, b, o); }
        state_update(lds, S, w, lane);
        __syncthreads();
        { __attribute__((address_space(3))) float* OO = (__attribute__((address_space(3))) float*)(lds + OFF_OO);
#pragma unroll
          for (int r = 0; r < 16; ++r) OO[(32 * tb + crow(r, hi)) * (RS_O / 4) + 32 * eb + r32] = o[r]; }
        __syncthreads();
        { const int t = tid >> 3, e0 = (tid & 7) * 16; const __attribute__((address_space(3))) f32x4* orow = (const __attribute__((address_space(3))) f32x4*)(lds + OFF_OO + t * RS_O + e0 * 4);
          f32x4 v[4]; float ss = 0.f;
#pragma unroll
          for (int k = 0; k < 4; ++k) { v[k] = orow[k]; ss += (v[k].x * v[k].x + v[k].y * v[k].y) + (v[k].z * v[k].z + v[k].w * v[k].w); }
          ss += __shfl_xor(ss, 1); ss += __shfl_xor(ss, 2); ss += __shfl_xor(ss, 4);
          const float rs = 1.0f / sqrtf(ss * (1.0f / HD) + NORM_EPS);
          const bf16_t* hgp = (const bf16_t*)(P.ws + WS_HG) + (size_t)(tc + t) * DH + h * HD + e0; const u32x4 ga = *(const u32x4*)hgp, gb = *(const u32x4*)(hgp + 8);
          const f32x4* nw = (const f32x4*)(P.hgrn_norm_w + e0); float y[16];
#pragma unroll
          for (int k = 0; k < 4; ++k) { const f32x4 n4 = nw[k]; const unsigned g01 = (k < 2) ? ga[2 * k] : gb[2 * (k - 2)], g23 = (k < 2) ? ga[2 * k + 1] : gb[2 * (k - 2) + 1];
              y[4 * k] = v[k].x * rs * n4.x * __uint_as_float(g01 << 16); y[4 * k + 1] = v[k].y * rs * n4.y * __uint_as_float(g01 & 0xffff0000u);
              y[4 * k + 2] = v[k].z * rs * n4.z * __uint_as_float(g23 << 16); y[4 * k + 3] = v[k].w * rs * n4.w * __uint_as_float(g23 & 0xffff0000u); }
          bf16_t* mp = (bf16_t*)(P.ws + WS_MIX) + (size_t)(tc + t) * DM + h * HD + e0;
          *(u32x4*)mp = (u32x4){pk2(y[0], y[1]), pk2(y[2], y[3]), pk2(y[4], y[5]), pk2(y[6], y[7])};
          *(u32x4*)(mp + 8) = (u32x4){pk2(y[8], y[9]), pk2(y[10], y[11]), pk2(y[12], y[13]), pk2(y[14], y[15])}; }
        __syncthreads();
    }
}
__device__ __forceinline__ void out_phase(const Params& P, int vcu, int nblk, lds_u8* lds) { for (int it = vcu; it < 256; it += nblk) out_item(P, it >> 2, it & 3, lds); }
#undef MFMA32
}


#define LAS __attribute__((address_space(3)))
#define XB_TMO      128
#define XB_XCNT(j)  (256  + 64 * (j))
#define XB_XSUB(j)  (1280 + 64 * (j))
#define XB_XGEN(j)  (2304 + 64 * (j))
#define XB_TOP      3328
#define XB_TOPGEN   3392
#define XCD_BAR_WORDS 3456
#define XB_SPIN_CAP (1u << 18)
__device__ __forceinline__ unsigned xb_ld(unsigned* p)              { return __hip_atomic_load(p, __ATOMIC_RELAXED, __HIP_MEMORY_SCOPE_AGENT); }
__device__ __forceinline__ unsigned xb_add(unsigned* p, unsigned v) { return __hip_atomic_fetch_add(p, v, __ATOMIC_RELAXED, __HIP_MEMORY_SCOPE_AGENT); }
__device__ __forceinline__ unsigned xb_xcc_id() { return (unsigned)__builtin_amdgcn_s_getreg((3 << 11) | 20) & 0xFu; }
#define XB_SPIN(cond, bar) do { unsigned _sp = 0; while (cond) { __builtin_amdgcn_s_sleep(1); \
    if ((++_sp & 255u) == 0u) { if (xb_ld(&(bar)[XB_TMO])) break; if (_sp > XB_SPIN_CAP) { atomicAdd(&(bar)[XB_TMO], 1u); break; } } } } while (0)
struct XcdBarrier { unsigned* bar; unsigned x; volatile LAS unsigned* st; };
__device__ __forceinline__ XcdBarrier xcd_barrier_post(unsigned* bar, volatile LAS unsigned* st) {
    XcdBarrier b; b.bar = bar; b.x = xb_xcc_id(); b.st = st;
    if (threadIdx.x == 0) (void)xb_add(&bar[XB_XCNT(b.x)], 1u);
    return b;
}
__device__ __forceinline__ void xcd_barrier_complete(unsigned* bar, unsigned x, unsigned& nloc, unsigned& nx) {
    const unsigned G = gridDim.x * gridDim.y * gridDim.z;
    unsigned sum, cnt, mine, sp = 0u;
    for (;;) {
        sum = 0u; cnt = 0u; mine = 0u;
#pragma unroll
        for (unsigned j = 0; j < 16; ++j) { const unsigned c = xb_ld(&bar[XB_XCNT(j)]); sum += c; cnt += (c > 0u) ? 1u : 0u; mine = (j == x) ? c : mine; }
        if (sum == G) break;
        __builtin_amdgcn_s_sleep(1);
        if ((++sp & 255u) == 0u) { if (xb_ld(&bar[XB_TMO])) break; if (sp > XB_SPIN_CAP) { atomicAdd(&bar[XB_TMO], 1u); break; } }
    }
    nloc = mine > 0u ? mine : 1u; nx = cnt > 0u ? cnt : 1u;
}
__device__ __forceinline__ void xcd_barrier(const XcdBarrier& b) {
    asm volatile("s_waitcnt vmcnt(0)" ::: "memory");
    __syncthreads();
    if (threadIdx.x == 0) {
        unsigned* bar = b.bar;
        __builtin_amdgcn_s_waitcnt(0);
        unsigned nloc = b.st[0], nx = b.st[1];
        if (nloc == 0u) { xcd_barrier_complete(bar, b.x, nloc, nx); b.st[0] = nloc; b.st[1] = nx; }
        const unsigned old = xb_add(&bar[XB_XSUB(b.x)], 1u);
        const unsigned gen = old / nloc;
        if (old + 1u == (gen + 1u) * nloc) {
            __builtin_amdgcn_fence(__ATOMIC_RELEASE, "agent");
            asm volatile("s_waitcnt vmcnt(0)" ::: "memory");
            const unsigned og = xb_add(&bar[XB_TOP], 1u);
            const unsigned tg = og / nx;
            if (og + 1u == (tg + 1u) * nx) xb_add(&bar[XB_TOPGEN], 1u);
            else XB_SPIN(xb_ld(&bar[XB_TOPGEN]) == tg, bar);
            __builtin_amdgcn_fence(__ATOMIC_ACQUIRE, "agent");
            xb_add(&bar[XB_XGEN(b.x)], 1u);
            asm volatile("s_waitcnt vmcnt(0)" ::: "memory");
        } else {
            XB_SPIN(xb_ld(&bar[XB_XGEN(b.x)]) == gen, bar);
            __builtin_amdgcn_fence(__ATOMIC_ACQUIRE, "agent");
            asm volatile("s_waitcnt vmcnt(0)" ::: "memory");
        }
    }
    __syncthreads();
}
constexpr int CW_BAR = 131072;
constexpr int MISC_OFF = 147456 - 64;
constexpr int NWAVES = 8;
constexpr int LDS_BYTES = 147456;
constexpr int N_PHASES = 7;
struct Args { Params P; int ph_lo, ph_hi, flags, pad; };

__device__ __forceinline__ void final_norm_phase(const Params& P, int bid, int nblk) {
    const int lane = threadIdx.x & 63, wave = threadIdx.x >> 6, gw = bid * NWAVES + wave, ngw = nblk * NWAVES;
    const float* rowsq = (const float*)(P.ws + WS_CTL) + CT_ROWSQ;
    for (int m = gw; m < T; m += ngw) {
        f32x4* yr = (f32x4*)(P.out + (size_t)m * DM) + lane; const f32x4* wr = (const f32x4*)P.final_norm_w + lane;
        const float rstd = 1.0f / sqrtf(rowsq[m] * (1.0f / DM) + NORM_EPS);
#pragma unroll
        for (int j = 0; j < 4; ++j) { const f32x4 v = yr[64 * j], w = wr[64 * j]; yr[64 * j] = (f32x4){v.x * rstd * w.x, v.y * rstd * w.y, v.z * rstd * w.z, v.w * rstd * w.w}; }
    }
}

__global__ void __launch_bounds__(NWAVES * 64, 2) mk_fwd(Args a) {
    extern __shared__ __attribute__((aligned(16))) unsigned char lds[];
    const Params& P = a.P;
    const int G = gridDim.x, bx = blockIdx.x;
    const int vcu = (G % 8 == 0) ? (bx % 8) * (G / 8) + bx / 8 : bx;
    const int lo = a.ph_lo, hi = a.ph_hi;
#define IN(k) (lo <= (k) && (k) < hi)
#define SEAM(k) do { if (IN(k) && IN((k) + 1)) xcd_barrier(bar); } while (0)
    if (threadIdx.x < 16) ((LAS unsigned*)((LAS unsigned char*)lds + MISC_OFF))[threadIdx.x] = 0u;
    __syncthreads();
    const XcdBarrier bar = xcd_barrier_post((unsigned*)(P.ws + WS_CTL) + CW_BAR, (volatile LAS unsigned*)((LAS unsigned char*)lds + MISC_OFF));
    if (IN(0)) {
        prologue_phase(P, bx, G, (float*)lds);
        float* rowsq = (float*)(P.ws + WS_CTL) + CT_ROWSQ;
        for (int i = bx * (NWAVES * 64) + threadIdx.x; i < T; i += G * NWAVES * 64) rowsq[i] = 0.f;
    }
    SEAM(0);
    if (IN(1)) {
        pg8::Gemm g{(const bf16_t*)(P.ws + WS_XN), (const bf16_t*)(P.ws + WS_WIN), T, DIN, DM}; pg8::StaticOrder S; S.init(T, DIN, G, bx);
        EpiIn E{P};
        pg8::gemm_phase<EpiIn, pg8::StaticOrder, true, true>((PG8_LAS unsigned char*)lds, g, S, E);
    }
    SEAM(1);
    if (IN(2)) hg::local_phase(P, vcu, G, (hg::lds_u8*)lds);
    SEAM(2);
    if (IN(3)) hg::scan_phase(P, bx, G);
    SEAM(3);
    if (IN(4)) { att::attn_phase(P, vcu, G, (char*)lds); hg::out_phase(P, vcu, G, (hg::lds_u8*)lds); }
    SEAM(4);
    if (IN(5)) {
        pg8::Gemm g{(const bf16_t*)(P.ws + WS_MIX), (const bf16_t*)(P.ws + WS_WOUT), T, DM, DM}; pg8::StaticOrder S; S.init(T, DM, G, bx);
        EpiOut E{P};
        pg8::gemm_phase<EpiOut, pg8::StaticOrder, false, true>((PG8_LAS unsigned char*)lds, g, S, E);
    }
    SEAM(5);
    if (IN(6)) final_norm_phase(P, bx, G);
#undef IN
#undef SEAM
}

static int g_grid = 0;
static void launch_phases(const Params& P, int lo, int hi, hipStream_t stream) {
    Args a{}; a.P = P; a.ph_lo = lo; a.ph_hi = hi; a.flags = 0; a.pad = 0;
    if (hipMemsetAsync(P.ws + WS_CTL + (size_t)CW_BAR * 4, 0, XCD_BAR_WORDS * 4, stream) != hipSuccess) { fprintf(stderr, "kernel_launch: memset of the barrier words failed\n"); return; }
    hipLaunchKernelGGL(mk_fwd, dim3(g_grid), dim3(NWAVES * 64), LDS_BYTES, stream, a);
    const hipError_t e = hipPeekAtLastError();
    if (e != hipSuccess) fprintf(stderr, "kernel_launch: launch [%d,%d) failed: %s (grid %d)\n", lo, hi, hipGetErrorString(e), g_grid);
}

extern "C" void kernel_launch(void* const* d_in, const int* in_sizes, int n_in, void* d_out, int out_size, void* d_ws, size_t ws_size, hipStream_t stream) {
    if (n_in != 12 || in_sizes[0] != T * DM || out_size != T * DM || ws_size < 256 * MiB) { fprintf(stderr, "kernel_launch: unexpected shapes (n_in %d in0 %d out %d ws %zu)\n", n_in, n_in > 0 ? in_sizes[0] : -1, out_size, ws_size); return; }
    if (g_grid == 0) {
        int dev = 0, cus = 0, per_cu = 0;
        if (hipGetDevice(&dev) != hipSuccess || hipDeviceGetAttribute(&cus, hipDeviceAttributeMultiprocessorCount, dev) != hipSuccess) { fprintf(stderr, "kernel_launch: device query failed\n"); g_grid = -1; return; }
        if (hipFuncSetAttribute((const void*)mk_fwd, hipFuncAttributeMaxDynamicSharedMemorySize, LDS_BYTES) != hipSuccess) { fprintf(stderr, "kernel_launch: hipFuncSetAttribute failed\n"); g_grid = -1; return; }
        if (hipOccupancyMaxActiveBlocksPerMultiprocessor(&per_cu, (const void*)mk_fwd, NWAVES * 64, LDS_BYTES) != hipSuccess || per_cu < 1) { fprintf(stderr, "kernel_launch: occupancy query says %d blocks per CU\n", per_cu); per_cu = 1; }
        (void)hipGetLastError();
        g_grid = cus * (per_cu < 1 ? 1 : 1);
    }
    if (g_grid < 0) return;
    Params P{};
    P.x = (const float*)d_in[0]; P.norm_w = (const float*)d_in[1]; P.w_in = (const float*)d_in[2]; P.lb_logits = (const float*)d_in[3]; P.hgrn_norm_w = (const float*)d_in[4];
    P.lq1 = (const float*)d_in[5]; P.lk1 = (const float*)d_in[6]; P.lq2 = (const float*)d_in[7]; P.lk2 = (const float*)d_in[8]; P.diff_norm_w = (const float*)d_in[9];
    P.w_out = (const float*)d_in[10]; P.final_norm_w = (const float*)d_in[11]; P.out = (float*)d_out; P.ws = (unsigned char*)d_ws;
    launch_phases(P, 0, N_PHASES, stream);
}
```

Before: 879.7 us.

## Rework differential attention loop with buffer-to-LDS DMA and lazy max softmax

Rewrites the attention inner loop. K/V tiles now go straight from global memory into LDS through buffer_load...lds DMA with swizzled source offsets, replacing register staging and explicit LDS writes. The running max is folded into the QK^T accumulator init (negm), so the max is only updated when it grows past a threshold. The exp2 of the next tile is interleaved with the PV MFMAs, and Q fragments are cached in LDS to free registers. The epilogue is also restructured: the lambda scale and 1/l normalisation are reordered, and the gate/mix writes are vectorised through a padded LDS transpose. opaque_tid is used to keep thread-index math out of SGPR hoisting, and the inline-asm m0/DMA sequencing adds fragility.

```diff
diff --git a/kernel.hip b/kernel.hip
--- a/kernel.hip
+++ b/kernel.hip
@@ -51,6 +51,7 @@
     for (int o = 1; o < 64; o <<= 1) v += __shfl_xor(v, o);
     return v;
 }
+__device__ __forceinline__ int opaque_tid() { int t = threadIdx.x; asm volatile("" : "+v"(t)); return t; }
 __device__ __forceinline__ float sigmoidf_(float v) { return 1.0f / (1.0f + __expf(-v)); }
 __device__ __forceinline__ float siluf_(float v) { return v / (1.0f + __expf(-v)); }
 
@@ -311,7 +312,7 @@
 };
 template <class Epi, class Sched, bool ALIGN_EPI = false, bool SP2 = false>
 __device__ __forceinline__ void gemm_phase(PG8_LAS unsigned char* lds, const Gemm g, const Sched& S, const Epi& E) {
-    const int tid = threadIdx.x, wid = __builtin_amdgcn_readfirstlane(tid >> 6), lane = tid & 63, wr = wid >> 2, wc = wid & 3, fr = lane & 15, fq = lane >> 4;
+    const int tid = opaque_tid(), wid = __builtin_amdgcn_readfirstlane(tid >> 6), lane = tid & 63, wr = wid >> 2, wc = wid & 3, fr = lane & 15, fq = lane >> 4;
     const int K = g.K, nt = K / BK;
     unsigned voffA[2], voffB[2];
 #pragma unroll
@@ -482,7 +483,7 @@
 typedef float f32x16 __attribute__((ext_vector_type(16)));
 constexpr int QBLK = 32, KVBLK = 64, QB = 128;
 constexpr int SHM_V = KVBLK * 128 * 2, SHM_K = KVBLK * 128 * 2;
-constexpr int OFF_V = 0, OFF_K = 2 * SHM_V, OFF_WS = 2 * SHM_V + 2 * SHM_K, OFF_X = OFF_WS + 8 * 64 * 4, LDS_BYTES = OFF_X + 4 * 4096 * 4;
+constexpr int OFF_V = 0, OFF_K = 2 * SHM_V, OFF_WS = 2 * SHM_V + 2 * SHM_K, OFF_X = OFF_WS + 8 * 64 * 4, XW = 4224  , LDS_BYTES = OFF_X + 4 * XW * 4;
 constexpr float THR = 8.f;
 #define KSWZ(row, colB) ((row) * 256 + ((colB) ^ (((row) & 7) << 4)))
 #define SBAR() __builtin_amdgcn_sched_barrier(0)
@@ -496,34 +497,33 @@
 #pragma unroll
     for (int r = 0; r < 16; ++r) { const int c = (r & 3) + 8 * (r >> 2); if (dq - c < 0) p0[r] = NEG; if (dq - c - 32 < 0) p1[r] = NEG; }
 }
-__device__ __forceinline__ void partialSM(f32x16& p0, f32x16& p1, float& m_reg, float& mn, float& alpha) {
-    float pmax = p0[0];
-#pragma unroll
-    for (int r = 1; r < 16; ++r) pmax = fmaxf(pmax, p0[r]);
-#pragma unroll
-    for (int r = 0; r < 16; ++r) pmax = fmaxf(pmax, p1[r]);
-    { auto rr = __builtin_amdgcn_permlane32_swap(__float_as_uint(pmax), __float_as_uint(pmax), false, false);
-      pmax = fmaxf(__uint_as_float(rr[0]), __uint_as_float(rr[1])); }
-    if (__builtin_expect(__all((pmax - m_reg) <= THR), 1)) { mn = m_reg; alpha = 1.f; }
-    else { mn = fmaxf(m_reg, pmax); alpha = __builtin_amdgcn_exp2f(m_reg - mn); m_reg = mn; }
-#pragma unroll
-    for (int r = 0; r < 16; ++r) p0[r] = p0[r] - mn;
-#pragma unroll
-    for (int r = 0; r < 16; ++r) p1[r] = p1[r] - mn;
-#pragma unroll
-    for (int r = 0; r < 16; ++r) p0[r] = __builtin_amdgcn_exp2f(p0[r]);
-}
-__device__ __forceinline__ void finishSM(f32x16& p0, f32x16& p1, float alpha, float& l_reg, bf16x8& pa0, bf16x8& pa1, bf16x8& pa2, bf16x8& pa3) {
-#pragma unroll
-    for (int r = 0; r < 16; ++r) p1[r] = __builtin_amdgcn_exp2f(p1[r]);
-    float ps = 0;
-#pragma unroll
-    for (int r = 0; r < 16; ++r) ps += p0[r];
-#pragma unroll
-    for (int r = 0; r < 16; ++r) ps += p1[r];
-    { auto rr = __builtin_amdgcn_permlane32_swap(__float_as_uint(ps), __float_as_uint(ps), false, false);
-      ps = __uint_as_float(rr[0]) + __uint_as_float(rr[1]); }
-    l_reg = l_reg * alpha + ps;
+__device__ __forceinline__ float rowmax32(const f32x16& p0, const f32x16& p1) {
+    float a = fmaxf(fmaxf(p0[0], p0[1]), p1[0]), b = fmaxf(fmaxf(p0[2], p0[3]), p1[1]); a = fmaxf(fmaxf(a, p1[2]), p1[3]);
+#pragma unroll
+    for (int r = 4; r < 16; r += 4) { a = fmaxf(fmaxf(a, p0[r]), p0[r + 1]); b = fmaxf(fmaxf(b, p0[r + 2]), p0[r + 3]); a = fmaxf(fmaxf(a, p1[r]), p1[r + 1]); b = fmaxf(fmaxf(b, p1[r + 2]), p1[r + 3]); }
+    float m = fmaxf(a, b);
+    auto rr = __builtin_amdgcn_permlane32_swap(__float_as_uint(m), __float_as_uint(m), false, false);
+    return fmaxf(__uint_as_float(rr[0]), __uint_as_float(rr[1]));
+}
+template <bool FIRST>
+__device__ __forceinline__ float decide(f32x16& p0, f32x16& p1, float& l_reg, f32x16& negm) {
+    const float rm = rowmax32(p0, p1); float alpha = 1.f;
+    if (FIRST || __builtin_expect(__any(rm > THR), 0)) {
+        const float dl = FIRST ? rm : fmaxf(rm, 0.f); const float nm = negm[0] - dl;
+#pragma unroll
+        for (int r = 0; r < 16; ++r) { p0[r] -= dl; p1[r] -= dl; }
+#pragma unroll
+        for (int r = 0; r < 16; ++r) negm[r] = nm;
+        asm volatile("" : "+v"(negm));
+        if (!FIRST) { alpha = __builtin_amdgcn_exp2f(-dl); l_reg *= alpha; }
+    }
+    return alpha;
+}
+__device__ __forceinline__ void finishP(const f32x16& p0, const f32x16& p1, float& l_reg, bf16x8& pa0, bf16x8& pa1, bf16x8& pa2, bf16x8& pa3) {
+    float s0 = p0[0] + p0[1], s1 = p1[0] + p1[1];
+#pragma unroll
+    for (int r = 2; r < 16; r += 2) { s0 += p0[r] + p0[r + 1]; s1 += p1[r] + p1[r + 1]; }
+    l_reg += s0 + s1;
 #define PK4(P, B_, OUT) do { unsigned a0 = cvtpk(P[B_+0], P[B_+1]), a1 = cvtpk(P[B_+2], P[B_+3]);                          \
         unsigned b0 = cvtpk(P[B_+4], P[B_+5]), b1 = cvtpk(P[B_+6], P[B_+7]);                                             \
         auto r0 = __builtin_amdgcn_permlane32_swap(a0, b0, false, false); auto r1 = __builtin_amdgcn_permlane32_swap(a1, b1, false, false); \
@@ -532,129 +532,175 @@
 #undef PK4
 }
 template <int KB>
-__device__ __forceinline__ void qkt(f32x16& p0, f32x16& p1, const char* K_lds, int r32, int hi, int comp, const bf16x8* qr) {
-    p0 = f32x16{}; p1 = f32x16{};
-    const char* kb[4];
-#pragma unroll
-    for (int dd = 0; dd < 4; ++dd) kb[dd] = K_lds + KB * SHM_K + KSWZ(r32, (dd * 16 + hi * 8) * 2) + comp * 128;
-#pragma unroll
-    for (int d0 = 0; d0 < 4; ++d0) { const char* a = kb[d0];
+__device__ __forceinline__ void qkt(f32x16& p0, f32x16& p1, const char* K_lds, int kx, const char* qf, const f32x16& negm) {
+    p0 = negm; p1 = negm;
+#pragma unroll
+    for (int d0 = 0; d0 < 4; ++d0) { const char* a = K_lds + KB * SHM_K + (kx ^ (d0 * 32));
         bf16x8 b0 = *reinterpret_cast<const bf16x8*>(a);
         bf16x8 b1 = *reinterpret_cast<const bf16x8*>(a + 32 * 256);
-        p0 = __builtin_amdgcn_mfma_f32_32x32x16_bf16(b0, qr[d0], p0, 0, 0, 0);
-        p1 = __builtin_amdgcn_mfma_f32_32x32x16_bf16(b1, qr[d0], p1, 0, 0, 0); }
-}
-template <int VB>
-__device__ __forceinline__ void pv_tile(f32x16* o, int vb0, bf16x8 pa0, bf16x8 pa1, bf16x8 pa2, bf16x8 pa3) {
-#define TRRD(dst, off) asm volatile("ds_read_b64_tr_b16 %0, %1 offset:%2" : "=&v"(dst) : "v"(vb0), "i"(off) : "memory")
-#define PV_D0(d0) do { s16x4 l0, l1, l2, l3, h0, h1, h2, h3; constexpr int b_ = VB * SHM_V + v_rd_off(d0, 0, 0);   \
-        TRRD(l0, b_); TRRD(h0, b_ + 2048); TRRD(l1, b_ + 4096); TRRD(h1, b_ + 6144); TRRD(l2, b_ + 8192); TRRD(h2, b_ + 10240); TRRD(l3, b_ + 12288); TRRD(h3, b_ + 14336); \
-        asm volatile("s_waitcnt lgkmcnt(0)" ::: "memory"); SBAR();   \
-        o[d0] = __builtin_amdgcn_mfma_f32_32x32x16_bf16(pa0, (bf16x8){l0[0], l0[1], l0[2], l0[3], h0[0], h0[1], h0[2], h0[3]}, o[d0], 0, 0, 0);   \
-        o[d0] = __builtin_amdgcn_mfma_f32_32x32x16_bf16(pa1, (bf16x8){l1[0], l1[1], l1[2], l1[3], h1[0], h1[1], h1[2], h1[3]}, o[d0], 0, 0, 0);   \
-        o[d0] = __builtin_amdgcn_mfma_f32_32x32x16_bf16(pa2, (bf16x8){l2[0], l2[1], l2[2], l2[3], h2[0], h2[1], h2[2], h2[3]}, o[d0], 0, 0, 0);   \
-        o[d0] = __builtin_amdgcn_mfma_f32_32x32x16_bf16(pa3, (bf16x8){l3[0], l3[1], l3[2], l3[3], h3[0], h3[1], h3[2], h3[3]}, o[d0], 0, 0, 0); } while (0)
-    PV_D0(0); PV_D0(1); PV_D0(2); PV_D0(3);
-#undef PV_D0
-#undef TRRD
+        const bf16x8 q = *reinterpret_cast<const bf16x8*>(qf + d0 * 1024);
+        p0 = __builtin_amdgcn_mfma_f32_32x32x16_bf16(b0, q, p0, 0, 0, 0);
+        p1 = __builtin_amdgcn_mfma_f32_32x32x16_bf16(b1, q, p1, 0, 0, 0); }
+}
+typedef short v4i16_t __attribute__((ext_vector_type(4)));
+typedef __attribute__((address_space(3))) const char* lds_cptr;
+__device__ __forceinline__ s16x4 vtr(lds_cptr p) { return __builtin_bit_cast(s16x4, __builtin_amdgcn_ds_read_tr16_b64_v4i16((__attribute__((address_space(3))) v4i16_t*)p)); }
+template <int VB, bool EXPS>
+__device__ __forceinline__ void pv_tile(f32x16* o, lds_cptr vp0, bf16x8 pa0, bf16x8 pa1, bf16x8 pa2, bf16x8 pa3, f32x16& X0, f32x16& X1) {
+#define VFR(d0, ks) ({ const s16x4 l_ = vtr(vp0 + VB * SHM_V + v_rd_off(d0, ks, 0)), h_ = vtr(vp0 + VB * SHM_V + v_rd_off(d0, ks, 1)); (bf16x8){l_[0], l_[1], l_[2], l_[3], h_[0], h_[1], h_[2], h_[3]}; })
+#define E2(X, B_) do { if (EXPS) { X[B_] = __builtin_amdgcn_exp2f(X[B_]); X[B_ + 1] = __builtin_amdgcn_exp2f(X[B_ + 1]); } } while (0)
+    bf16x8 fa0, fa1, fa2, fa3;
+#define PVD(d0, XA, BA, XB, BB) do { fa0 = VFR(d0, 0); fa1 = VFR(d0, 1); fa2 = VFR(d0, 2); fa3 = VFR(d0, 3); SBAR();  \
+    o[d0] = __builtin_amdgcn_mfma_f32_32x32x16_bf16(pa0, fa0, o[d0], 0, 0, 0); E2(XA, BA);          \
+    o[d0] = __builtin_amdgcn_mfma_f32_32x32x16_bf16(pa1, fa1, o[d0], 0, 0, 0); E2(XA, BA + 2);      \
+    o[d0] = __builtin_amdgcn_mfma_f32_32x32x16_bf16(pa2, fa2, o[d0], 0, 0, 0); E2(XB, BB);          \
+    o[d0] = __builtin_amdgcn_mfma_f32_32x32x16_bf16(pa3, fa3, o[d0], 0, 0, 0); E2(XB, BB + 2); SBAR(); } while (0)
+    PVD(0, X0, 0, X0, 4); PVD(1, X0, 8, X0, 12); PVD(2, X1, 0, X1, 4); PVD(3, X1, 8, X1, 12);
+#undef PVD
+#undef VFR
+#undef E2
 }
 
 __device__ __forceinline__ void attn_unit(const Params& P, int h, int qb, char* lds) {
-    const int tid = threadIdx.x, wid = __builtin_amdgcn_readfirstlane(tid >> 6), lane = tid & 63, r32 = lane & 31, hi = lane >> 5;
+    const int tid = opaque_tid(), wid = __builtin_amdgcn_readfirstlane(tid >> 6), lane = tid & 63, r32 = lane & 31, hi = lane >> 5;
     const int comp = wid >> 2, wq = wid & 3;
     const int q0 = qb * QB, NT = 2 * qb + 2;
     const int qlo = q0 + wq * QBLK, qm = qlo + r32 - 4 * hi;
-    const bf16_t* DQ = (const bf16_t*)(P.ws + WS_DQ); const bf16_t* Kh = (const bf16_t*)(P.ws + WS_DK) + h * HD; const bf16_t* Vh = (const bf16_t*)(P.ws + WS_DV) + h * HD;
+    const bf16_t* DQ = (const bf16_t*)(P.ws + WS_DQ);
     char* V_lds = lds + OFF_V; char* K_lds = lds + OFF_K;
     float* ws = (float*)(lds + OFF_WS) + wid * 64; float* li_l = ws; float* al_l = ws + 32;
-    float m_reg = -1e30f, l_reg = 0; f32x16 o[4] = {};
-    const int sr = tid >> 4, sc = (tid & 15) * 8, vst0 = v_st(sr, sc), vst1 = v_st(32 + sr, sc), kws = KSWZ(sr, sc * 2);
-    const int vb0 = (int)(uintptr_t)V_lds + v_rd_base(lane);
-    bf16x8 qr[4];
-#pragma unroll
-    for (int d0 = 0; d0 < 4; ++d0) qr[d0] = *(const bf16x8*)(DQ + (size_t)(qlo + r32) * DH + h * HD + comp * 64 + d0 * 16 + hi * 8);
-    bf16x8 st_v0, st_v1, st_k0, st_k1;
-#define ROWP(p, k0, rr) ((p) + (size_t)((k0) + (rr)) * DH + sc)
-#define VMW() asm volatile("s_waitcnt vmcnt(0)" ::: "memory")
-#define SLOAD(k0) do { st_v0 = *(const bf16x8*)ROWP(Vh, k0, sr); st_v1 = *(const bf16x8*)ROWP(Vh, k0, 32 + sr); st_k0 = *(const bf16x8*)ROWP(Kh, k0, sr); st_k1 = *(const bf16x8*)ROWP(Kh, k0, 32 + sr); } while (0)
-#define SWRITE(bf) do { *(bf16x8*)(V_lds + (bf) * SHM_V + vst0) = st_v0; *(bf16x8*)(V_lds + (bf) * SHM_V + vst1) = st_v1; \
-                        *(bf16x8*)(K_lds + (bf) * SHM_K + kws) = st_k0; *(bf16x8*)(K_lds + (bf) * SHM_K + kws + 32 * 256) = st_k1; } while (0)
+    float l_reg = 0.f; f32x16 o[4]; f32x16 negm;
+    { float zf = 0.f; asm volatile("" : "+v"(zf));
+#pragma unroll
+      for (int r = 0; r < 16; ++r) { negm[r] = zf; o[0][r] = zf; o[1][r] = zf; o[2][r] = zf; o[3][r] = zf; } }
+    const int kx = r32 * 256 + comp * 128 + ((hi * 16) ^ ((r32 & 7) << 4));
+    const lds_cptr vp0 = (lds_cptr)V_lds + v_rd_base(lane);
+    char* qf = lds + OFF_X + wid * 4096 + lane * 16;
+#pragma unroll
+    for (int d0 = 0; d0 < 4; ++d0) *(bf16x8*)(qf + d0 * 1024) = *(const bf16x8*)(DQ + (size_t)(qlo + r32) * DH + h * HD + comp * 64 + d0 * 16 + hi * 8);
+    const __amdgpu_buffer_rsrc_t rsK = __builtin_amdgcn_make_buffer_rsrc((void*)(P.ws + WS_DK), 0, (unsigned)((size_t)T * DH * 2), 0x00020000);
+    const __amdgpu_buffer_rsrc_t rsV = __builtin_amdgcn_make_buffer_rsrc((void*)(P.ws + WS_DV), 0, (unsigned)((size_t)T * DH * 2), 0x00020000);
+    int voK0, voK1, voV0, voV1;
+    { const int c0 = (2 * wid) * 64 + lane, c1 = c0 + 64;
+      auto ksrc = [&](int ci) { const int row = ci >> 4, cc = (ci & 15) ^ (row & 7); return (row * DH + h * HD + cc * 8) * 2; };
+      auto vsrc = [&](int ci) { const int st = ci >> 5, kk = (st >> 2) * 8 + ((ci & 31) >> 2), c = (st & 3) * 32 + (ci & 3) * 8;
+                                const int k = (kk & ~0xC) | ((kk & 4) << 1) | ((kk & 8) >> 1); return (k * DH + h * HD + c) * 2; };
+      voK0 = ksrc(c0); voK1 = ksrc(c1); voV0 = vsrc(c0); voV1 = vsrc(c1); }
+    const unsigned ldsK = (unsigned)(uintptr_t)K_lds + (unsigned)wid * 2048u, ldsV = (unsigned)(uintptr_t)V_lds + (unsigned)wid * 2048u;
+#define DMA1(rs, vo, m0v, so) asm volatile("s_nop 4\n\ts_mov_b32 m0, %0\n\ts_nop 0\n\tbuffer_load_dwordx4 %1, %2, %3 offen lds" :: "s"(m0v), "v"(vo), "s"(rs), "s"(so) : "m0", "memory")
+#define DMA_K(t, bf) do { const unsigned so_ = (unsigned)__builtin_amdgcn_readfirstlane((t) * KVBLK * DH * 2), m_ = (unsigned)__builtin_amdgcn_readfirstlane(ldsK + (bf) * SHM_K); DMA1(rsK, voK0, m_, so_); DMA1(rsK, voK1, m_ + 1024u, so_); } while (0)
+#define DMA_V(t, bf) do { const unsigned so_ = (unsigned)__builtin_amdgcn_readfirstlane((t) * KVBLK * DH * 2), m_ = (unsigned)__builtin_amdgcn_readfirstlane(ldsV + (bf) * SHM_V); DMA1(rsV, voV0, m_, so_); DMA1(rsV, voV1, m_ + 1024u, so_); } while (0)
+#define WAIT_BAR(N) asm volatile("s_waitcnt vmcnt(" #N ") lgkmcnt(0)\n\ts_barrier" ::: "memory")
 #define RESC(a) do { if (__any((a) < 1.f)) { if (hi == 0) al_l[r32] = (a); asm volatile("s_waitcnt lgkmcnt(0)" ::: "memory");              \
-                     _Pragma("unroll") for (int d_ = 0; d_ < 4; ++d_) _Pragma("unroll") for (int r = 0; r < 16; ++r) o[d_][r] *= al_l[crow(r, hi)]; } } while (0)
+                     _Pragma("unroll") for (int d_ = 0; d_ < 4; ++d_) _Pragma("unroll") for (int r = 0; r < 16; ++r) o[d_][r] *= al_l[4 * hi + (r & 3) + 8 * (r >> 2)]; } } while (0)
 #define KBASE(t) ((t) * KVBLK)
 #define MASKT(P0_, P1_, t) do { const int kb_ = KBASE(t); if (kb_ + KVBLK - 1 > qlo) mask_tile(P0_, P1_, qm - kb_); } while (0)
-    f32x16 pA0, pA1, pB0, pB1; float mnA, mnB, alA, alB; bf16x8 pa0, pa1, pa2, pa3;
-    SLOAD(KBASE(0)); VMW(); SWRITE(0); SBAR();
-    SLOAD(KBASE(1));
+    f32x16 pA0, pA1, pB0, pB1; float alX; bf16x8 pa0, pa1, pa2, pa3;
+    DMA_K(0, 0); DMA_V(0, 0); DMA_K(1, 1);
+    WAIT_BAR(2);
+    SBAR(); qkt<0>(pA0, pA1, K_lds, kx, qf, negm);
+    MASKT(pA0, pA1, 0); (void)decide<true>(pA0, pA1, l_reg, negm);
+#pragma unroll
+    for (int r = 0; r < 16; ++r) { pA0[r] = __builtin_amdgcn_exp2f(pA0[r]); pA1[r] = __builtin_amdgcn_exp2f(pA1[r]); }
+    DMA_V(1, 1);
+    WAIT_BAR(2);
+#define HALF_STEP(PX0, PX1, PY0, PY1, t, KB, VB, SB) do {                                                                    \
+        DMA_K((t) + 1, SB);                                                                                                   \
+        SBAR(); qkt<KB>(PX0, PX1, K_lds, kx, qf, negm);                                                                       \
+        finishP(PY0, PY1, l_reg, pa0, pa1, pa2, pa3); SBAR();                                                                 \
+        MASKT(PX0, PX1, (t)); alX = decide<false>(PX0, PX1, l_reg, negm); SBAR();                                             \
+        pv_tile<VB, true>(o, vp0, pa0, pa1, pa2, pa3, PX0, PX1);                                                              \
+        WAIT_BAR(2);                                                                                                          \
+        DMA_V((t) + 1, SB);                                                                                                   \
+        RESC(alX);                                                                                                            \
+        WAIT_BAR(2); } while (0)
+    for (int t = 1; t + 1 < NT; t += 2) {
+        HALF_STEP(pB0, pB1, pA0, pA1, t, 1, 0, 0);
+        HALF_STEP(pA0, pA1, pB0, pB1, t + 1, 0, 1, 1);
+    }
+    SBAR(); qkt<1>(pB0, pB1, K_lds, kx, qf, negm);
+    finishP(pA0, pA1, l_reg, pa0, pa1, pa2, pa3); SBAR();
+    MASKT(pB0, pB1, NT - 1); alX = decide<false>(pB0, pB1, l_reg, negm); SBAR();
+    pv_tile<0, true>(o, vp0, pa0, pa1, pa2, pa3, pB0, pB1);
+    RESC(alX);
+    WAIT_BAR(0);
+    finishP(pB0, pB1, l_reg, pa0, pa1, pa2, pa3); SBAR();
+    pv_tile<1, false>(o, vp0, pa0, pa1, pa2, pa3, pB0, pB1);
+    { auto rr = __builtin_amdgcn_permlane32_swap(__float_as_uint(l_reg), __float_as_uint(l_reg), false, false); l_reg = __uint_as_float(rr[0]) + __uint_as_float(rr[1]); }
+    SBAR(); asm volatile("" ::: "memory");
+    int le = lane; asm volatile("" : "+v"(le));
+    const int r32e = le & 31, hie = le >> 5;
+    float* wse = (float*)(lds + OFF_WS) + wid * 64;
+    if (hie == 0) wse[r32e] = l_reg; asm volatile("s_waitcnt lgkmcnt(0)" ::: "memory");
+    {
+        float rli[16]; const float* lb_ = wse + 4 * hie;
+#pragma unroll
+        for (int r = 0; r < 16; ++r) rli[r] = __builtin_amdgcn_rcpf(lb_[(r & 3) + 8 * (r >> 2)]);
+        if (comp == 1) { const float lam = ((const float*)(P.ws + WS_CTL))[CT_LAM];
+#pragma unroll
+            for (int r = 0; r < 16; ++r) rli[r] *= lam; }
+#pragma unroll
+        for (int d0 = 0; d0 < 4; ++d0)
+#pragma unroll
+            for (int r = 0; r < 16; ++r) o[d0][r] *= rli[r];
+    }
     __syncthreads();
-    SBAR(); qkt<0>(pA0, pA1, K_lds, r32, hi, comp, qr);
-    MASKT(pA0, pA1, 0); partialSM(pA0, pA1, m_reg, mnA, alA);
-    VMW(); SWRITE(1);
-    __syncthreads();
-#define HALF_STEP(PX0, PX1, mnX, alX, PY0, PY1, alY, t, KB, VB, SB) do {                                                      \
-        SBAR(); qkt<KB>(PX0, PX1, K_lds, r32, hi, comp, qr);                                                                  \
-        finishSM(PY0, PY1, alY, l_reg, pa0, pa1, pa2, pa3); SBAR();                                                           \
-        if ((t) + 1 < NT) { SLOAD(KBASE((t) + 1)); SBAR(); }                                                                  \
-        pv_tile<VB>(o, vb0, pa0, pa1, pa2, pa3); MASKT(PX0, PX1, (t)); partialSM(PX0, PX1, m_reg, mnX, alX);                  \
-        __syncthreads();                                                                                                      \
-        if ((t) + 1 < NT) { VMW(); SWRITE(SB); }                                                                              \
-        RESC(alX); __syncthreads(); } while (0)
-    for (int t = 1; t + 1 < NT; t += 2) {
-        HALF_STEP(pB0, pB1, mnB, alB, pA0, pA1, alA, t, 1, 0, 0);
-        HALF_STEP(pA0, pA1, mnA, alA, pB0, pB1, alB, t + 1, 0, 1, 1);
-    }
-    SBAR(); qkt<1>(pB0, pB1, K_lds, r32, hi, comp, qr); SBAR();
-    finishSM(pA0, pA1, alA, l_reg, pa0, pa1, pa2, pa3); SBAR();
-    pv_tile<0>(o, vb0, pa0, pa1, pa2, pa3);
-    MASKT(pB0, pB1, NT - 1); partialSM(pB0, pB1, m_reg, mnB, alB); RESC(alB);
-    finishSM(pB0, pB1, alB, l_reg, pa0, pa1, pa2, pa3); SBAR(); pv_tile<1>(o, vb0, pa0, pa1, pa2, pa3);
-    if (hi == 0) li_l[r32] = l_reg; asm volatile("s_waitcnt lgkmcnt(0)" ::: "memory");
-    float rli[16];
-#pragma unroll
-    for (int r = 0; r < 16; ++r) rli[r] = __builtin_amdgcn_rcpf(li_l[crow(r, hi)]);
-    float* X = (float*)(lds + OFF_X) + wq * 4096;
+    float* X = (float*)(lds + OFF_X) + wq * XW;
+    float* Xl = X + le;
     if (comp == 1) {
-        const float lam = ((const float*)(P.ws + WS_CTL))[CT_LAM];
 #pragma unroll
         for (int d0 = 0; d0 < 4; ++d0)
 #pragma unroll
-            for (int r = 0; r < 16; ++r) X[(d0 * 16 + r) * 64 + lane] = o[d0][r] * rli[r] * lam;
+            for (int r = 0; r < 16; ++r) Xl[(d0 * 16 + r) * 64] = o[d0][r];
     }
     __syncthreads();
     if (comp == 0) {
-        float ss[16];
 #pragma unroll
         for (int r = 0; r < 16; ++r) { float s = 0.f;
 #pragma unroll
-            for (int d0 = 0; d0 < 4; ++d0) { const float v = o[d0][r] * rli[r] - X[(d0 * 16 + r) * 64 + lane]; o[d0][r] = v; s += v * v; }
-            ss[r] = s; }
-#pragma unroll
-        for (int r = 0; r < 16; ++r) { float s = ss[r]; s += __shfl_xor(s, 1); s += __shfl_xor(s, 2); s += __shfl_xor(s, 4); s += __shfl_xor(s, 8); s += __shfl_xor(s, 16);
-            ss[r] = (1.0f - LAMBDA_INIT) / sqrtf(s * (1.0f / HD) + SUBLN_EPS); }
-        const bf16_t* DG = (const bf16_t*)(P.ws + WS_DG) + h * HD; bf16_t* MIX = (bf16_t*)(P.ws + WS_MIX) + DH + h * HD;
-        float nw[4];
-#pragma unroll
-        for (int d0 = 0; d0 < 4; ++d0) nw[d0] = P.diff_norm_w[d0 * 32 + r32];
-#pragma unroll
-        for (int r = 0; r < 16; ++r) { const int t = qlo + crow(r, hi);
-#pragma unroll
-            for (int d0 = 0; d0 < 4; ++d0) { const int d = d0 * 32 + r32;
-                const float y = o[d0][r] * ss[r] * nw[d0] * bf2f(DG[(size_t)t * DH + d]);
-                const float yn = __shfl_xor(y, 1);
-                if ((r32 & 1) == 0) *(unsigned*)(MIX + (size_t)t * DM + d) = pk2(y, yn); } }
+            for (int d0 = 0; d0 < 4; ++d0) { const float v = o[d0][r] - Xl[(d0 * 16 + r) * 64]; o[d0][r] = v; s += v * v; }
+            s += __shfl_xor(s, 1); s += __shfl_xor(s, 2); s += __shfl_xor(s, 4); s += __shfl_xor(s, 8); s += __shfl_xor(s, 16);
+            const float rs = (1.0f - LAMBDA_INIT) / sqrtf(s * (1.0f / HD) + SUBLN_EPS);
+#pragma unroll
+            for (int d0 = 0; d0 < 4; ++d0) o[d0][r] *= rs; }
+        asm volatile("s_waitcnt lgkmcnt(0)" ::: "memory"); SBAR();
+        float* Xb = X + 4 * hie * 132 + r32e;
+#pragma unroll
+        for (int r = 0; r < 16; ++r)
+#pragma unroll
+            for (int d0 = 0; d0 < 4; ++d0) Xb[((r & 3) + 8 * (r >> 2)) * 132 + d0 * 32] = o[d0][r];
+        asm volatile("s_waitcnt lgkmcnt(0)" ::: "memory"); SBAR();
+        const int row = le >> 1, hf = le & 1, t = qlo + row;
+        const bf16_t* DGp = (const bf16_t*)(P.ws + WS_DG) + (size_t)t * DH + h * HD + hf * 64; bf16_t* MXp = (bf16_t*)(P.ws + WS_MIX) + (size_t)t * DM + DH + h * HD + hf * 64;
+        const float* nwp = P.diff_norm_w + hf * 64; const float* xr = X + row * 132 + hf * 64;
+#pragma unroll
+        for (int ps = 0; ps < 2; ++ps) {
+            u32x4 g[4]; f32x4 y[8], nw[8];
+#pragma unroll
+            for (int k = 0; k < 4; ++k) g[k] = *(const u32x4*)(DGp + ps * 32 + k * 8);
+#pragma unroll
+            for (int k = 0; k < 8; ++k) { y[k] = *(const f32x4*)(xr + ps * 32 + k * 4); nw[k] = *(const f32x4*)(nwp + ps * 32 + k * 4); }
+#pragma unroll
+            for (int k = 0; k < 4; ++k) { u32x4 w;
+#pragma unroll
+                for (int j = 0; j < 2; ++j) { const f32x4 yy = y[2 * k + j] * nw[2 * k + j]; const unsigned g01 = g[k][2 * j], g23 = g[k][2 * j + 1];
+                    w[2 * j] = pk2(yy.x * __uint_as_float(g01 << 16), yy.y * __uint_as_float(g01 & 0xffff0000u)); w[2 * j + 1] = pk2(yy.z * __uint_as_float(g23 << 16), yy.w * __uint_as_float(g23 & 0xffff0000u)); }
+                *(u32x4*)(MXp + ps * 32 + k * 8) = w; }
+            asm volatile("" ::: "memory");
+        }
     }
     __syncthreads();
-#undef ROWP
-#undef VMW
-#undef SLOAD
-#undef SWRITE
+#undef DMA1
+#undef DMA_K
+#undef DMA_V
+#undef WAIT_BAR
 #undef RESC
 #undef KBASE
 #undef MASKT
 #undef HALF_STEP
 }
 __device__ __forceinline__ void attn_phase(const Params& P, int vcu, int nblk, char* lds) {
-    for (int it = vcu; it < 256; it += nblk) { const int h = it >> 6, j = it & 63; attn_unit(P, h, 127 - j, lds); attn_unit(P, h, j, lds); }
+    for (int it = vcu; it < 256; it += nblk) { const int h = it >> 6, j = it & 63; for (int u = 0; u < 2; ++u) attn_unit(P, h, u ? j : 127 - j, lds); }
 }
 #undef KSWZ
 #undef SBAR
@@ -680,7 +726,7 @@
 
 template <bool FULL>
 __device__ __forceinline__ void chunk_prep(const Params& P, int h, int tc, lds_u8* lds, float& bs0, float& bs1) {
-    const int tid = threadIdx.x, d2 = tid & 63, rg = tid >> 6;
+    const int tid = opaque_tid(), d2 = tid & 63, rg = tid >> 6;
     const float* Gp = (const float*)(P.ws + WS_G) + (size_t)(tc + 8 * rg) * DH + h * HD + 2 * d2;
     const bf16_t* Qp = (const bf16_t*)(P.ws + WS_HQ) + (size_t)(tc + 8 * rg) * DH + h * HD + 2 * d2;
     const bf16_t* Vp = (const bf16_t*)(P.ws + WS_HI) + (size_t)(tc + (tid >> 4)) * DH + h * HD + (tid & 15) * 8;
@@ -733,7 +779,7 @@
     return (float*)(P.ws + WS_US) + ((size_t)(sc * NH + h) * HD + 32 * (w >> 1)) * HD + 32 * (2 * (w & 1) + j) + (lane & 31);
 }
 __device__ __forceinline__ void local_item(const Params& P, int sc, int h, lds_u8* lds) {
-    const int tid = threadIdx.x, w = __builtin_amdgcn_readfirstlane(tid >> 6), lane = tid & 63, hi = lane >> 5;
+    const int tid = opaque_tid(), w = __builtin_amdgcn_readfirstlane(tid >> 6), lane = tid & 63, hi = lane >> 5;
     f32x16 S[2] = {}; float bs0 = 0.f, bs1 = 0.f;
     for (int c = 0; c < 4; ++c) {
         chunk_prep<false>(P, h, sc * 256 + c * 64, lds, bs0, bs1);
@@ -748,7 +794,7 @@
 }
 __device__ __forceinline__ void local_phase(const Params& P, int vcu, int nblk, lds_u8* lds) { for (int it = vcu; it < 256; it += nblk) local_item(P, it >> 2, it & 3, lds); }
 __device__ __forceinline__ void scan_phase(const Params& P, int bid, int nblk) {
-    const int tid = threadIdx.x; if (tid >= 256) return;
+    const int tid = opaque_tid(); if (tid >= 256) return;
     float* US = (float*)(P.ws + WS_US); const float* BS = (const float*)(P.ws + WS_BS);
     for (int i = bid * 256 + tid; i < NH * HD * HD; i += nblk * 256) {
         const int hd = i >> 7; float s = 0.f;
@@ -762,7 +808,7 @@
     }
 }
 __device__ __forceinline__ void out_item(const Params& P, int sc, int h, lds_u8* lds) {
-    const int tid = threadIdx.x, w = __builtin_amdgcn_readfirstlane(tid >> 6), lane = tid & 63, r32 = lane & 31, hi = lane >> 5;
+    const int tid = opaque_tid(), w = __builtin_amdgcn_readfirstlane(tid >> 6), lane = tid & 63, r32 = lane & 31, hi = lane >> 5;
     f32x16 S[2]; float bs0 = 0.f, bs1 = 0.f;
 #pragma unroll
     for (int j = 0; j < 2; ++j) { const float* up = us_ptr(P, sc, h, w, j, lane);
```

Result: faster. 828.7 us (-5.8%).
